# Kernel optimization log

Measured on AMD Instinct MI355X. Metric: run time of the kernel, lower is better.

## Reference

```python
"""Hybrid post-norm (DeepNorm) diffusion backbone over a flattened latent grid with a context prefix.

Layers alternate token mixers (layer i uses mixer i mod 2), each followed by a SwiGLU FFN:
  mixer 0: 2-D neighbourhood attention (min(8,ROWS) x 16 clamped window, learned per-head 2-D
           relative-position bias) where latent queries also see all context keys in the same softmax;
  mixer 1: multi-scale centred mean pooling (windows 2/4/8/16 on four channel groups, minus the
           token), per-group linear map and per-channel scale; context pooled as its own sequence.
Every sub-layer: x <- LayerNorm(alpha * x + gate * f(x * (1 + scale) + shift)), with (shift, scale, gate)
from SiLU(c) (latent) or SiLU(c_ctx) (context) through the layer's adaLN linear map.

Inputs:  x (BATCH, SEQ, D_MODEL), c (BATCH, D_MODEL), ctx (BATCH, CTX_LEN, D_MODEL), c_ctx (D_MODEL,)
         plus per-layer parameters (see setup_inputs).
Output:  latent stream (BATCH, SEQ, D_MODEL).
"""
import jax, jax.numpy as jnp
from jax import lax
import numpy as np

D_MODEL = 2048
BATCH = 4
SEQ = 4096
DEPTH = 4

CTX_LEN = 256
GRID_W = 64
N_MIXERS = 2
N_HEADS = 16
HEAD_DIM = D_MODEL // N_HEADS
WIN_ROWS = 8
WIN_COLS = 16
Q_COLS = 16
K_COLS = Q_COLS + WIN_COLS
POOL_WINDOWS = (2, 4, 8, 16)
N_POOL_GROUPS = len(POOL_WINDOWS)
POOL_GROUP = D_MODEL // N_POOL_GROUPS
D_FF = -(-8 * D_MODEL // (3 * 256)) * 256
N_ADA = 6
LN_EPS = 1e-5
DN_ALPHA = (2 * DEPTH) ** 0.25
DN_BETA = (8 * DEPTH) ** -0.25
N_NA_LAYERS = len([i for i in range(DEPTH) if i % N_MIXERS == 0])
N_POOL_LAYERS = DEPTH - N_NA_LAYERS


def layer_norm(x, g, b):
    xf = x.astype(jnp.float32)
    mu = xf.mean(-1, keepdims=True)
    var = jnp.square(xf - mu).mean(-1, keepdims=True)
    y = (xf - mu) * lax.rsqrt(var + LN_EPS) * g.astype(jnp.float32) + b.astype(jnp.float32)
    return y.astype(x.dtype)


def ada_params(cond, w, b):
    return jnp.split(jax.nn.silu(cond) @ w + b, N_ADA, axis=-1)


def modulate(x, shift, scale):
    return x * (1 + scale) + shift


def split_heads(t):
    return t.reshape(*t.shape[:-1], N_HEADS, HEAD_DIM)


def neighbourhood_attention(q, k, v, k_ctx, v_ctx, rpb):
    B, L = q.shape[0], q.shape[1]
    rows = L // GRID_W
    kr = min(WIN_ROWS, rows)
    n_cb = GRID_W // Q_COLS
    scale = HEAD_DIM ** -0.5
    q_col = np.arange(GRID_W).reshape(n_cb, Q_COLS)
    win_start = np.clip(q_col - WIN_COLS // 2, 0, GRID_W - WIN_COLS)
    band_start = np.clip(np.arange(n_cb) * Q_COLS - WIN_COLS // 2, 0, GRID_W - K_COLS)
    key_col_np = band_start[:, None] + np.arange(K_COLS)
    kc = key_col_np[:, None, :]
    col_ok = (kc >= win_start[:, :, None]) & (kc < win_start[:, :, None] + WIN_COLS)
    col_ok = jnp.asarray(col_ok)[:, :, None, :]
    dc_idx = jnp.asarray(np.clip(kc - q_col[:, :, None] + WIN_COLS - 1, 0, 2 * WIN_COLS - 2))[:, :, None, :]
    key_col = jnp.asarray(key_col_np)
    qg = q.reshape(B, rows, GRID_W, N_HEADS, HEAD_DIM)
    kg = k.reshape(B, rows, GRID_W, N_HEADS, HEAD_DIM)
    vg = v.reshape(B, rows, GRID_W, N_HEADS, HEAD_DIM)
    n_win = kr * K_COLS

    def row_block(r):
        r0 = jnp.clip(r - kr // 2, 0, rows - kr)
        q_blk = lax.dynamic_index_in_dim(qg, r, axis=1, keepdims=False).reshape(B, n_cb, Q_COLS, N_HEADS, HEAD_DIM)
        k_blk = lax.dynamic_slice_in_dim(kg, r0, kr, axis=1)[:, :, key_col]
        v_blk = lax.dynamic_slice_in_dim(vg, r0, kr, axis=1)[:, :, key_col]
        dr_idx = (r0 + jnp.arange(kr) - r + WIN_ROWS - 1)[None, None, :, None]
        bias = rpb[:, dr_idx, dc_idx]
        s_win = jnp.einsum('bjqhd,brjkhd->bhjqrk', q_blk, k_blk).astype(jnp.float32) * scale
        s_win = jnp.where(col_ok, s_win + bias.astype(jnp.float32), -jnp.inf)
        s_win = s_win.reshape(B, N_HEADS, n_cb, Q_COLS, n_win)
        s_ctx = jnp.einsum('bjqhd,bchd->bhjqc', q_blk, k_ctx).astype(jnp.float32) * scale
        p = jax.nn.softmax(jnp.concatenate([s_win, s_ctx], axis=-1), axis=-1).astype(v.dtype)
        p_win = p[..., :n_win].reshape(B, N_HEADS, n_cb, Q_COLS, kr, K_COLS)
        p_ctx = p[..., n_win:]
        o = (jnp.einsum('bhjqrk,brjkhd->bjqhd', p_win, v_blk)
             + jnp.einsum('bhjqc,bchd->bjqhd', p_ctx, v_ctx))
        return o.reshape(B, GRID_W, D_MODEL)

    o = lax.map(row_block, jnp.arange(rows))
    return jnp.moveaxis(o, 0, 1).reshape(B, L, D_MODEL)


def context_attention(q_ctx, k_ctx, v_ctx):
    B, C = q_ctx.shape[0], q_ctx.shape[1]
    s = jnp.einsum('bqhd,bkhd->bhqk', q_ctx, k_ctx).astype(jnp.float32) * HEAD_DIM ** -0.5
    p = jax.nn.softmax(s, axis=-1).astype(v_ctx.dtype)
    return jnp.einsum('bhqk,bkhd->bqhd', p, v_ctx).reshape(B, C, D_MODEL)


def multiscale_pool(h, w_pool, scale):
    B, L, _ = h.shape
    hf = h.astype(jnp.float32)
    csum = jnp.concatenate([jnp.zeros_like(hf[:, :1]), lax.cumsum(hf, axis=1)], axis=1)
    t = np.arange(L)
    groups = []
    for g, w in enumerate(POOL_WINDOWS):
        lo = np.clip(t - w // 2, 0, L)
        hi = np.clip(t - w // 2 + w, 0, L)
        sl = slice(g * POOL_GROUP, (g + 1) * POOL_GROUP)
        cg = csum[..., sl]
        mean = (cg[:, hi] - cg[:, lo]) / jnp.asarray(hi - lo, dtype=jnp.float32)[:, None]
        groups.append(mean - hf[..., sl])
    pooled = jnp.stack(groups, axis=2).astype(h.dtype)
    y = jnp.einsum('blgc,gcd->blgd', pooled, w_pool).reshape(B, L, D_MODEL)
    return y * scale


def swiglu(h, w_in, w_out):
    gate, up = jnp.split(h @ w_in, 2, axis=-1)
    return (jax.nn.silu(gate) * up) @ w_out


def setup_inputs(seed: int = 0) -> dict:
    key = jax.random.key(seed)
    ks = jax.random.split(key, 20)
    f32 = jnp.float32

    def nrm(k, shape, s):
        return jax.random.normal(k, shape, f32) * s

    v_scale = jnp.concatenate([jnp.ones((2 * D_MODEL,), f32), jnp.full((D_MODEL,), DN_BETA, f32)])
    return {
        "x": nrm(ks[0], (BATCH, SEQ, D_MODEL), 1.0),
        "c": nrm(ks[1], (BATCH, D_MODEL), 1.0),
        "ctx": nrm(ks[2], (BATCH, CTX_LEN, D_MODEL), 1.0),
        "c_ctx": nrm(ks[3], (D_MODEL,), 1.0),
        "ada_w": nrm(ks[4], (DEPTH, D_MODEL, N_ADA * D_MODEL), 0.5 * D_MODEL ** -0.5),
        "ada_b": nrm(ks[5], (DEPTH, N_ADA * D_MODEL), 0.02),
        "ln_mix_g": 1.0 + nrm(ks[6], (DEPTH, D_MODEL), 0.02),
        "ln_mix_b": nrm(ks[7], (DEPTH, D_MODEL), 0.02),
        "ln_ffn_g": 1.0 + nrm(ks[8], (DEPTH, D_MODEL), 0.02),
        "ln_ffn_b": nrm(ks[9], (DEPTH, D_MODEL), 0.02),
        "na_w_qkv": nrm(ks[10], (N_NA_LAYERS, D_MODEL, 3 * D_MODEL), D_MODEL ** -0.5) * v_scale,
        "na_w_o": nrm(ks[11], (N_NA_LAYERS, D_MODEL, D_MODEL), DN_BETA * D_MODEL ** -0.5),
        "na_rpb": nrm(ks[12], (N_NA_LAYERS, N_HEADS, 2 * WIN_ROWS - 1, 2 * WIN_COLS - 1), 0.1),
        "pool_w": nrm(ks[13], (N_POOL_LAYERS, N_POOL_GROUPS, POOL_GROUP, POOL_GROUP), DN_BETA * POOL_GROUP ** -0.5),
        "pool_scale": 1.0 + nrm(ks[14], (N_POOL_LAYERS, D_MODEL), 0.05),
        "ffn_w_in": nrm(ks[15], (DEPTH, D_MODEL, 2 * D_FF), D_MODEL ** -0.5),
        "ffn_w_out": nrm(ks[16], (DEPTH, D_FF, D_MODEL), DN_BETA * D_FF ** -0.5),
    }


def reference(x, c, ctx, c_ctx, ada_w, ada_b, ln_mix_g, ln_mix_b, ln_ffn_g, ln_ffn_b,
              na_w_qkv, na_w_o, na_rpb, pool_w, pool_scale, ffn_w_in, ffn_w_out):
    last_na = max(i for i in range(DEPTH) if i % N_MIXERS == 0)
    xc = ctx
    for i in range(DEPTH):
        use_na = i % N_MIXERS == 0
        j = i // N_MIXERS
        update_ctx = i < last_na
        sh1, sc1, g1, sh2, sc2, g2 = [m[:, None, :] for m in ada_params(c, ada_w[i], ada_b[i])]
        h = modulate(x, sh1, sc1)
        if update_ctx or use_na:
            csh1, csc1, cg1, csh2, csc2, cg2 = ada_params(c_ctx, ada_w[i], ada_b[i])
            hc = modulate(xc, csh1, csc1)
        if use_na:
            w_qkv = na_w_qkv[j]
            q, k, v = [split_heads(t) for t in jnp.split(h @ w_qkv, 3, axis=-1)]
            k_c, v_c = [split_heads(t) for t in jnp.split(hc @ w_qkv[:, D_MODEL:], 2, axis=-1)]
            y = neighbourhood_attention(q, k, v, k_c, v_c, na_rpb[j]) @ na_w_o[j]
            if update_ctx:
                q_c = split_heads(hc @ w_qkv[:, :D_MODEL])
                yc = context_attention(q_c, k_c, v_c) @ na_w_o[j]
        else:
            y = multiscale_pool(h, pool_w[j], pool_scale[j])
            if update_ctx:
                yc = multiscale_pool(hc, pool_w[j], pool_scale[j])
        x = layer_norm(DN_ALPHA * x + g1 * y, ln_mix_g[i], ln_mix_b[i])
        x = layer_norm(DN_ALPHA * x + g2 * swiglu(modulate(x, sh2, sc2), ffn_w_in[i], ffn_w_out[i]),
                       ln_ffn_g[i], ln_ffn_b[i])
        if update_ctx:
            xc = layer_norm(DN_ALPHA * xc + cg1 * yc, ln_mix_g[i], ln_mix_b[i])
            xc = layer_norm(DN_ALPHA * xc + cg2 * swiglu(modulate(xc, csh2, csc2), ffn_w_in[i], ffn_w_out[i]),
                            ln_ffn_g[i], ln_ffn_b[i])
    return x
```

## Files before the change

### kernel.hip

```cpp
#include <hip/hip_runtime.h>
#include <cstdio>
#include <cstdint>

#ifndef MK_ONE_LAUNCH
#define MK_ONE_LAUNCH 1
#endif

namespace pg8 {
#define PG8_LAS __attribute__((address_space(3)))
typedef unsigned short bf16_t;
typedef short bf16x8 __attribute__((ext_vector_type(8)));
typedef float f32x4 __attribute__((ext_vector_type(4)));
typedef unsigned u32x4 __attribute__((ext_vector_type(4)));
constexpr int BM = 256, BK = 64, HALF = 128, HTB = HALF * BK * 2  , STAGE_BYTES = 8 * HTB, NXCD = 8, WGM = 8;

__host__ __device__ __forceinline__ int lds_byte(int r, int c) { const int st = (r >> 4) * 2 + (c >> 5), rr = r & 15, cc = c & 31, ob = rr * 64 + cc * 2; return st * 1024 + (ob ^ (((ob >> 9) & 1) << 5)); }
__host__ __device__ __forceinline__ void stage_rc(int b, int& R, int& C) { const int st = b / 1024, sb = b % 1024, swz = sb ^ (((sb >> 9) & 1) << 5); R = (st >> 1) * 16 + swz / 64; C = (st & 1) * 32 + (swz % 64) / 2; }
__host__ __device__ __forceinline__ int perm32(int rho) { const int n = rho >> 4, i = rho & 15; return 8 * (i >> 2) + 4 * n + (i & 3); }

__device__ __forceinline__ int opaque_v(int v) { asm volatile("" : "+v"(v)); return v; }
__device__ __forceinline__ int opaque_s(int v) { asm volatile("" : "+s"(v)); return v; }
struct Unit { int pm, pn, ks; };
struct Gemm { const bf16_t* A; const bf16_t* Bt; int M, N, K, lda, ldb, grp_pn, grp_k; };

struct StaticOrder {
    int nM, nN, nwg, G, c;
    __host__ __device__ void init(int M, int N, int G_, int c_) { nM = M / BM; nN = N / BM; nwg = nM * nN; G = G_; c = c_; }
    __host__ __device__ bool next(int i, Unit& u) const {
        const long L = (long)i * G + c; if (L >= nwg) return false;
        int wgid = (int)L; { const int q = nwg / NXCD, r = nwg % NXCD, xcd = wgid % NXCD, off = wgid / NXCD; wgid = (xcd < r ? xcd * (q + 1) : r * (q + 1) + (xcd - r) * q) + off; }
        const int nig = WGM * nN, gid = wgid / nig, fm = gid * WGM, gsz = (nM - fm) < WGM ? (nM - fm) : WGM;
        u.pm = fm + ((wgid % nig) % gsz); u.pn = (wgid % nig) / gsz; u.ks = 0; return true;
    }
    __device__ __forceinline__ void a_ready(const Unit&) const {}
    __device__ __forceinline__ void done(const Unit&) const {}
};

struct SplitOrder {
    int pm0, nN, nsplit, nunits, G, c;
    __host__ __device__ void init(int pm0_, int nM, int nN_, int nsplit_, int G_, int c_) { pm0 = pm0_; nN = nN_; nsplit = nsplit_; nunits = nM * nN_ * nsplit_; G = G_; c = c_; }
    __host__ __device__ bool next(int i, Unit& u) const { const long L = (long)i * G + c; if (L >= nunits) return false; const int l = (int)L, tile = l / nsplit; u.ks = l % nsplit; u.pn = tile % nN; u.pm = pm0 + tile / nN; return true; }
    __device__ __forceinline__ void a_ready(const Unit&) const {}
    __device__ __forceinline__ void done(const Unit&) const {}
};

__device__ __forceinline__ unsigned cvt_pk_bf16(float lo, float hi) { unsigned r; asm volatile("v_cvt_pk_bf16_f32 %0, %1, %2" : "=v"(r) : "v"(lo), "v"(hi)); return r; }

struct EpiBf16 {
    static constexpr bool PERM = true, AFTER_DRAIN = false;
    bf16_t* O; int ldc;
    __device__ __forceinline__ void operator()(const f32x4 (&acc)[2][2][4][2], const Unit& u, int wr, int wc, int fr, int fq) const {
        const int row0 = u.pm * BM + wr * 64 + fr; const int col0 = u.pn * BM + wc * 32 + 8 * fq;
#pragma unroll
        for (int ai = 0; ai < 2; ++ai)
#pragma unroll
            for (int m = 0; m < 4; ++m) { bf16_t* rowp = O + (size_t)(row0 + ai * HALF + m * 16) * ldc + col0;
#pragma unroll
                for (int bj = 0; bj < 2; ++bj) { const f32x4 v0 = acc[ai][bj][m][0], v1 = acc[ai][bj][m][1];
                    u32x4 w; w.x = cvt_pk_bf16(v0[0], v0[1]); w.y = cvt_pk_bf16(v0[2], v0[3]); w.z = cvt_pk_bf16(v1[0], v1[1]); w.w = cvt_pk_bf16(v1[2], v1[3]);
                    *(u32x4*)(rowp + bj * HALF) = w; } }
    }
};
struct EpiSwiGLU {
    static constexpr bool PERM = true, AFTER_DRAIN = false;
    bf16_t* O; int ldc;
    __device__ __forceinline__ float act(float g, float u) const { return g * u * __builtin_amdgcn_rcpf(1.0f + __builtin_amdgcn_exp2f(g * -1.44269504089f)); }
    __device__ __forceinline__ void operator()(const f32x4 (&acc)[2][2][4][2], const Unit& u, int wr, int wc, int fr, int fq) const {
        const int row0 = u.pm * BM + wr * 64 + fr; const int col0 = u.pn * HALF + wc * 32 + 8 * fq;
#pragma unroll
        for (int ai = 0; ai < 2; ++ai)
#pragma unroll
            for (int m = 0; m < 4; ++m) { bf16_t* rowp = O + (size_t)(row0 + ai * HALF + m * 16) * ldc + col0;
                const f32x4 g0 = acc[ai][0][m][0], g1 = acc[ai][0][m][1], u0 = acc[ai][1][m][0], u1 = acc[ai][1][m][1];
                u32x4 w; w.x = cvt_pk_bf16(act(g0[0], u0[0]), act(g0[1], u0[1])); w.y = cvt_pk_bf16(act(g0[2], u0[2]), act(g0[3], u0[3]));
                w.z = cvt_pk_bf16(act(g1[0], u1[0]), act(g1[1], u1[1])); w.w = cvt_pk_bf16(act(g1[2], u1[2]), act(g1[3], u1[3]));
                *(u32x4*)rowp = w; }
    }
};
struct EpiRes {
    static constexpr bool PERM = false, AFTER_DRAIN = false;
    float* X; float* Xo; int ldx; const float* gate; int gate_stride; const float* colscale; float alpha;
    __device__ __forceinline__ void operator()(const f32x4 (&acc)[2][2][4][2], const Unit& u, int wr, int wc, int fr, int fq) const {
        const int row0 = u.pm * BM + wr * 64 + fr, col0 = u.pn * BM + wc * 32 + 4 * fq;
        const int cond = u.pm < 64 ? (u.pm >> 4) : 4;
        const float* gp = gate + (size_t)cond * gate_stride + col0;
        f32x4 gv[2][2];
#pragma unroll
        for (int bj = 0; bj < 2; ++bj)
#pragma unroll
            for (int n = 0; n < 2; ++n) { gv[bj][n] = *(const f32x4*)(gp + bj * HALF + n * 16); if (colscale) gv[bj][n] = gv[bj][n] * *(const f32x4*)(colscale + col0 + bj * HALF + n * 16); }
#pragma unroll
        for (int ai = 0; ai < 2; ++ai) {
            f32x4 xv[4][2][2];
#pragma unroll
            for (int m = 0; m < 4; ++m) { const float* rowp = X + (size_t)(row0 + ai * HALF + m * 16) * ldx + col0;
#pragma unroll
                for (int bj = 0; bj < 2; ++bj)
#pragma unroll
                    for (int n = 0; n < 2; ++n) xv[m][bj][n] = *(const f32x4*)(rowp + bj * HALF + n * 16); }
#pragma unroll
            for (int m = 0; m < 4; ++m) { float* rowo = Xo + (size_t)(row0 + ai * HALF + m * 16) * ldx + col0;
#pragma unroll
                for (int bj = 0; bj < 2; ++bj)
#pragma unroll
                    for (int n = 0; n < 2; ++n) *(f32x4*)(rowo + bj * HALF + n * 16) = xv[m][bj][n] * alpha + gv[bj][n] * acc[ai][bj][m][n]; }
            asm volatile("" ::: "memory"); }
    }
};

struct EpiPart {
    static constexpr bool PERM = false, AFTER_DRAIN = false;
    float* P; int ldp, pm_base; size_t slice_stride;
    __device__ __forceinline__ void operator()(const f32x4 (&acc)[2][2][4][2], const Unit& u, int wr, int wc, int fr, int fq) const {
        const int row0 = (u.pm - pm_base) * BM + wr * 64 + fr, col0 = u.pn * BM + wc * 32 + 4 * fq; float* base = P + (size_t)u.ks * slice_stride;
#pragma unroll
        for (int ai = 0; ai < 2; ++ai)
#pragma unroll
            for (int m = 0; m < 4; ++m) { float* rowp = base + (size_t)(row0 + ai * HALF + m * 16) * ldp + col0;
#pragma unroll
                for (int bj = 0; bj < 2; ++bj)
#pragma unroll
                    for (int n = 0; n < 2; ++n) *(f32x4*)(rowp + bj * HALF + n * 16) = acc[ai][bj][m][n]; }
    }
};

template <class Epi, class Sched, bool ALIGN_EPI = false, bool SP2 = false>
__device__ __forceinline__ void gemm_phase(PG8_LAS unsigned char* lds, const Gemm g, const Sched& S, const Epi& E) {
    const int tid = opaque_v(threadIdx.x), wid = __builtin_amdgcn_readfirstlane(tid >> 6), lane = tid & 63, wr = wid >> 2, wc = wid & 3, fr = lane & 15, fq = lane >> 4;
    const int K = g.K, nt = K / BK;
    unsigned voffA[2], voffB[2];
#pragma unroll
    for (int i = 0; i < 2; ++i) { int R, C; stage_rc(tid * 16 + i * 8192, R, C); const int Rb = Epi::PERM ? ((R & ~31) + perm32(R & 31)) : R;
        voffA[i] = (unsigned)(R * g.lda + C) * 2u; voffB[i] = (unsigned)(Rb * g.ldb + C) * 2u; }
    const size_t kstep = (size_t)(BK * 2);
    const size_t hstepA = (size_t)HALF * g.lda * 2, hstepB = (size_t)HALF * g.ldb * 2;
    const size_t tstepA = 2 * hstepA, tstepB = 2 * hstepB;
    const unsigned ldsw = (unsigned)wid * 1024u;
    const int aoff = lds_byte(wr * 64 + fr, fq * 8), boff = lds_byte(wc * 32 + fr, fq * 8);
#define PG8_SA(b, h) (((b) * 2 + (h)) * HTB)
#define PG8_SB(b, h) ((4 + (b) * 2 + (h)) * HTB)
#define PG8_STAGE(bufoff, gbase, voff) do { _Pragma("unroll") for (int _i = 0; _i < 2; ++_i) \
        __builtin_amdgcn_global_load_lds((const unsigned*)((const char*)(gbase) + (voff)[_i]), (PG8_LAS unsigned*)(lds + (bufoff) + ldsw + _i * 8192), 16, 0, 0); } while (0)
#define PG8_LDA(dst, b, h) do { _Pragma("unroll") for (int m = 0; m < 4; ++m) _Pragma("unroll") for (int k = 0; k < 2; ++k) dst[m][k] = *(const PG8_LAS bf16x8*)(lds + PG8_SA(b, h) + aoff + m * 2048 + k * 1024); } while (0)
#define PG8_LDB(dst, b, h) do { _Pragma("unroll") for (int n = 0; n < 2; ++n) _Pragma("unroll") for (int k = 0; k < 2; ++k) dst[n][k] = *(const PG8_LAS bf16x8*)(lds + PG8_SB(b, h) + boff + n * 2048 + k * 1024); } while (0)
#define PG8_MMA(ai, bj, At, Bt) do { __builtin_amdgcn_s_setprio(1); _Pragma("unroll") for (int m = 0; m < 4; ++m) _Pragma("unroll") for (int n = 0; n < 2; ++n) _Pragma("unroll") for (int k = 0; k < 2; ++k) \
        acc[ai][bj][m][n] = __builtin_amdgcn_mfma_f32_16x16x32_bf16(Bt[n][k], At[m][k], acc[ai][bj][m][n], 0, 0, 0); __builtin_amdgcn_s_setprio(0); } while (0)
#define PG8_WAIT_V(n) asm volatile("s_waitcnt vmcnt(" #n ")" ::: "memory")
#define PG8_WAIT_L(n) asm volatile("s_waitcnt lgkmcnt(" #n ")" ::: "memory")
#define PG8_BAR __builtin_amdgcn_s_barrier()
#define PG8_SCHED __builtin_amdgcn_sched_barrier(0)
#define PG8_AOF(u) ((size_t)(u).pm * tstepA + (size_t)(u).ks * (size_t)K * 2 + (g.grp_pn ? (size_t)((u).pn / g.grp_pn) * (size_t)g.grp_k * 2 : (size_t)0))
#define PG8_BOF(u) ((size_t)(u).pn * tstepB + (size_t)(u).ks * (size_t)K * 2)
    Unit cur, nxt; int ui = 0;
    if (!S.next(0, cur)) return;
    f32x4 acc[2][2][4][2];
#pragma unroll
    for (int a = 0; a < 2; ++a)
#pragma unroll
        for (int b = 0; b < 2; ++b)
#pragma unroll
            for (int m = 0; m < 4; ++m)
#pragma unroll
                for (int n = 0; n < 2; ++n) acc[a][b][m][n] = (f32x4){0.f, 0.f, 0.f, 0.f};
    bf16x8 At[4][2], B0[2][2], B1[2][2];
    const char* cA = (const char*)g.A + PG8_AOF(cur); const char* cB = (const char*)g.Bt + PG8_BOF(cur);
    S.a_ready(cur);
    if constexpr (SP2) {
        PG8_STAGE(PG8_SB(0, 0), cB, voffB); PG8_STAGE(PG8_SB(0, 1), cB + hstepB, voffB); PG8_STAGE(PG8_SA(0, 0), cA, voffA); PG8_STAGE(PG8_SA(0, 1), cA + hstepA, voffA);
        if (wr == 1) PG8_BAR;
        PG8_WAIT_V(2); PG8_BAR;
        PG8_STAGE(PG8_SB(1, 0), cB + kstep, voffB); PG8_STAGE(PG8_SA(1, 0), cA + kstep, voffA); PG8_STAGE(PG8_SB(1, 1), cB + hstepB + kstep, voffB);
        PG8_WAIT_V(6); PG8_BAR;
    } else {
        PG8_STAGE(PG8_SB(0, 0), cB, voffB); PG8_STAGE(PG8_SA(0, 0), cA, voffA); PG8_STAGE(PG8_SB(0, 1), cB + hstepB, voffB); PG8_STAGE(PG8_SA(0, 1), cA + hstepA, voffA);
        if (wr == 1) PG8_BAR;
        PG8_WAIT_V(4); PG8_BAR;
        PG8_STAGE(PG8_SB(1, 0), cB + kstep, voffB); PG8_STAGE(PG8_SA(1, 0), cA + kstep, voffA); PG8_STAGE(PG8_SB(1, 1), cB + hstepB + kstep, voffB);
        PG8_WAIT_V(6); PG8_BAR;
    }
    for (;;) {
        const bool has_next = S.next(ui + 1, nxt);
        const char* nA = has_next ? (const char*)g.A + PG8_AOF(nxt) : cA; const char* nB = has_next ? (const char*)g.Bt + PG8_BOF(nxt) : cB;
        for (int t = 0; t < nt; t += 2) {
            const bool last = (t == nt - 2);
            const char* a1 = cA + (size_t)(t + 1) * kstep;
            const char* a2 = last ? nA : cA + (size_t)(t + 2) * kstep; const char* b2 = last ? nB : cB + (size_t)(t + 2) * kstep;
            const char* a3 = a2 + kstep; const char* b3 = b2 + kstep;
            if (last && has_next) S.a_ready(nxt);
            if constexpr (SP2) {
            PG8_LDB(B0, 0, 0); PG8_LDB(B1, 0, 1); PG8_SCHED; PG8_LDA(At, 0, 0); PG8_STAGE(PG8_SA(1, 1), a1 + hstepA, voffA);
            PG8_WAIT_V(8); PG8_WAIT_L(0); PG8_BAR; PG8_MMA(0, 0, At, B0); PG8_MMA(0, 1, At, B1); PG8_BAR; PG8_SCHED;
            PG8_LDA(At, 0, 1); PG8_STAGE(PG8_SB(0, 0), b2, voffB); PG8_STAGE(PG8_SB(0, 1), b2 + hstepB, voffB); PG8_STAGE(PG8_SA(0, 0), a2, voffA);
            PG8_WAIT_V(8); PG8_WAIT_L(0); PG8_BAR; PG8_MMA(1, 0, At, B0); PG8_MMA(1, 1, At, B1); PG8_BAR; PG8_SCHED;
            PG8_LDB(B0, 1, 0); PG8_LDB(B1, 1, 1); PG8_SCHED; PG8_LDA(At, 1, 0); PG8_STAGE(PG8_SA(0, 1), a2 + hstepA, voffA);
            PG8_WAIT_V(8); PG8_WAIT_L(0); PG8_BAR; PG8_MMA(0, 0, At, B0); PG8_MMA(0, 1, At, B1); PG8_BAR; PG8_SCHED;
            PG8_LDA(At, 1, 1); PG8_STAGE(PG8_SB(1, 0), b3, voffB); PG8_STAGE(PG8_SB(1, 1), b3 + hstepB, voffB); PG8_STAGE(PG8_SA(1, 0), a3, voffA);
            PG8_WAIT_V(8); PG8_WAIT_L(0); PG8_BAR; PG8_MMA(1, 0, At, B0); PG8_MMA(1, 1, At, B1); PG8_BAR; PG8_SCHED;
            } else {
            PG8_LDB(B0, 0, 0); PG8_SCHED; PG8_LDA(At, 0, 0); PG8_STAGE(PG8_SA(1, 1), a1 + hstepA, voffA);
            PG8_WAIT_L(8); PG8_BAR; PG8_WAIT_L(0); PG8_MMA(0, 0, At, B0); PG8_BAR; PG8_SCHED;
            PG8_LDB(B1, 0, 1); PG8_STAGE(PG8_SB(0, 0), b2, voffB);
            PG8_BAR; PG8_WAIT_L(0); PG8_MMA(0, 1, At, B1); PG8_BAR;
            PG8_LDA(At, 0, 1); PG8_STAGE(PG8_SA(0, 0), a2, voffA);
            PG8_BAR; PG8_WAIT_L(0); PG8_MMA(1, 0, At, B0); PG8_BAR; PG8_SCHED;
            PG8_STAGE(PG8_SB(0, 1), b2 + hstepB, voffB);
            PG8_WAIT_V(6); PG8_BAR; PG8_MMA(1, 1, At, B1); PG8_BAR;
            PG8_LDB(B0, 1, 0); PG8_SCHED; PG8_LDA(At, 1, 0); PG8_STAGE(PG8_SA(0, 1), a2 + hstepA, voffA);
            PG8_WAIT_L(8); PG8_BAR; PG8_WAIT_L(0); PG8_MMA(0, 0, At, B0); PG8_BAR; PG8_SCHED;
            PG8_LDB(B1, 1, 1); PG8_STAGE(PG8_SB(1, 0), b3, voffB);
            PG8_BAR; PG8_WAIT_L(0); PG8_MMA(0, 1, At, B1); PG8_BAR;
            PG8_LDA(At, 1, 1); PG8_STAGE(PG8_SA(1, 0), a3, voffA);
            PG8_BAR; PG8_WAIT_L(0); PG8_MMA(1, 0, At, B0); PG8_BAR; PG8_SCHED;
            PG8_STAGE(PG8_SB(1, 1), b3 + hstepB, voffB);
            PG8_WAIT_V(6); PG8_BAR; PG8_MMA(1, 1, At, B1); PG8_BAR;
            }
        }
        if constexpr (ALIGN_EPI) { if (wr == 0) PG8_BAR; }
        if constexpr (!Epi::AFTER_DRAIN) { E(acc, cur, wr, wc, fr, fq); S.done(cur); }
        if (!has_next) break;
#pragma unroll
        for (int a = 0; a < 2; ++a)
#pragma unroll
            for (int b = 0; b < 2; ++b)
#pragma unroll
                for (int m = 0; m < 4; ++m)
#pragma unroll
                    for (int n = 0; n < 2; ++n) acc[a][b][m][n] = (f32x4){0.f, 0.f, 0.f, 0.f};
        cur = nxt; cA = nA; cB = nB; ++ui;
        if constexpr (ALIGN_EPI) { if (wr == 1) PG8_BAR; }
    }
    PG8_WAIT_V(0);
    if constexpr (!ALIGN_EPI) { if (wr == 0) PG8_BAR; }
    PG8_BAR;
#undef PG8_AOF
#undef PG8_BOF
#undef PG8_SA
#undef PG8_SB
#undef PG8_STAGE
#undef PG8_LDA
#undef PG8_LDB
#undef PG8_MMA
#undef PG8_WAIT_V
#undef PG8_WAIT_L
#undef PG8_BAR
#undef PG8_SCHED
}
}

constexpr int NWAVES = 8;
constexpr int D = 2048, BATCH = 4, SEQ = 4096, DEPTH = 4, CTXL = 256, GRIDW = 64, NH = 16, HD = 128;
constexpr int DFF = 5632, NADA = 6;
constexpr int ML = BATCH * SEQ;
constexpr int MC = BATCH * CTXL;
constexpr int MR = ML + MC;
constexpr int NCOND = BATCH + 1;
constexpr int ADAW = NADA * D;
constexpr float LN_EPS = 1e-5f;
constexpr float DN_ALPHA = 1.6817928305074290f;
constexpr float ATT_SCALE = 0.08838834764831845f;
constexpr int KSPLIT = 32;

constexpr size_t MiB = 1u << 20;
constexpr size_t WS_CTL = 0, CTL_ZERO_BYTES = 1 * MiB;
constexpr size_t WS_ADA = 1 * MiB;
constexpr size_t WS_PART = 2 * MiB;
constexpr size_t WS_WQKV = 34 * MiB;
constexpr size_t WS_WO = 82 * MiB;
constexpr size_t WS_WPOOL = 98 * MiB;
constexpr size_t WS_WIN = 102 * MiB;
constexpr size_t WS_WOUT = 278 * MiB;
constexpr size_t WS_X = 366 * MiB;
constexpr size_t WS_H = 502 * MiB;
constexpr size_t WS_QKV = 570 * MiB;
constexpr size_t WS_O = 774 * MiB;
constexpr size_t WS_ACT = 842 * MiB;
constexpr size_t WS_DUMX = 1030 * MiB;
constexpr size_t WS_DUMH = 1166 * MiB;
constexpr size_t WS_END = 1234 * MiB;
constexpr int CW_TMO = 0, CW_CODE = 1;
constexpr int CW_BAR = 4096;

constexpr int RING_OFF = 0, RING_BYTES = 131072;
constexpr int LDSCTL_OFF = RING_BYTES, MISC_OFF = LDSCTL_OFF + 320;
constexpr int LDS_BYTES = 147456;

#define GAS __attribute__((address_space(1)))
#define LAS __attribute__((address_space(3)))
typedef unsigned short bf16;
typedef unsigned v4u __attribute__((ext_vector_type(4)));
typedef unsigned v2u __attribute__((ext_vector_type(2)));
typedef float f32x4 __attribute__((ext_vector_type(4)));
typedef GAS unsigned gu32;
#define RLX_AGENT __ATOMIC_RELAXED, __HIP_MEMORY_SCOPE_AGENT
#define LDS_WAIT() asm volatile("s_waitcnt lgkmcnt(0)" ::: "memory")
#define VM_WAIT() asm volatile("s_waitcnt vmcnt(0)" ::: "memory")
__device__ __forceinline__ unsigned f2bf(float f) { unsigned u = __builtin_bit_cast(unsigned, f); return (u + 0x7fffu + ((u >> 16) & 1u)) >> 16; }
__device__ __forceinline__ unsigned pk2(float lo, float hi) { return f2bf(lo) | (f2bf(hi) << 16); }
__device__ __forceinline__ float bf_lo(unsigned w) { return __builtin_bit_cast(float, w << 16); }
__device__ __forceinline__ float bf_hi(unsigned w) { return __builtin_bit_cast(float, w & 0xffff0000u); }

#define XB_TMO      128
#define XB_XCNT(j)  (256  + 64 * (j))
#define XB_XSUB(j)  (1280 + 64 * (j))
#define XB_XGEN(j)  (2304 + 64 * (j))
#define XB_TOP      3328
#define XB_TOPGEN   3392
#define XCD_BAR_WORDS 3456
#define XB_SPIN_CAP (1u << 18)

__device__ __forceinline__ unsigned xb_ld(unsigned* p)              { return __hip_atomic_load(p, __ATOMIC_RELAXED, __HIP_MEMORY_SCOPE_AGENT); }
__device__ __forceinline__ unsigned xb_add(unsigned* p, unsigned v) { return __hip_atomic_fetch_add(p, v, __ATOMIC_RELAXED, __HIP_MEMORY_SCOPE_AGENT); }
__device__ __forceinline__ unsigned xb_xcc_id() { return (unsigned)__builtin_amdgcn_s_getreg((3 << 11) | 20) & 0xFu; }
#define XB_SPIN(cond, bar) do { unsigned _sp = 0; while (cond) { __builtin_amdgcn_s_sleep(1); \
    if ((++_sp & 255u) == 0u) { if (xb_ld(&(bar)[XB_TMO])) break; if (_sp > XB_SPIN_CAP) { atomicAdd(&(bar)[XB_TMO], 1u); break; } } } } while (0)

struct XcdBarrier { unsigned* bar; unsigned x; volatile LAS unsigned* st; };

__device__ __forceinline__ XcdBarrier xcd_barrier_post(unsigned* bar, volatile LAS unsigned* st) {
    XcdBarrier b; b.bar = bar; b.x = xb_xcc_id(); b.st = st;
    if (threadIdx.x == 0) (void)xb_add(&bar[XB_XCNT(b.x)], 1u);
    return b;
}
__device__ __forceinline__ void xcd_barrier_complete(unsigned* bar, unsigned x, unsigned& nloc, unsigned& nx) {
    const unsigned G = gridDim.x * gridDim.y * gridDim.z;
    unsigned sum, cnt, mine, sp = 0u;
    for (;;) {
        sum = 0u; cnt = 0u; mine = 0u;
#pragma unroll
        for (unsigned j = 0; j < 16; ++j) { const unsigned c = xb_ld(&bar[XB_XCNT(j)]); sum += c; cnt += (c > 0u) ? 1u : 0u; mine = (j == x) ? c : mine; }
        if (sum == G) break;
        __builtin_amdgcn_s_sleep(1);
        if ((++sp & 255u) == 0u) { if (xb_ld(&bar[XB_TMO])) break; if (sp > XB_SPIN_CAP) { atomicAdd(&bar[XB_TMO], 1u); break; } }
    }
    nloc = mine > 0u ? mine : 1u; nx = cnt > 0u ? cnt : 1u;
}
__device__ __forceinline__ void xcd_barrier(const XcdBarrier& b) {
    asm volatile("s_waitcnt vmcnt(0)" ::: "memory");
    __syncthreads();
    if (threadIdx.x == 0) {
        unsigned* bar = b.bar;
        __builtin_amdgcn_s_waitcnt(0);
        unsigned nloc = b.st[0], nx = b.st[1];
        if (nloc == 0u) { xcd_barrier_complete(bar, b.x, nloc, nx); b.st[0] = nloc; b.st[1] = nx; }
        const unsigned old = xb_add(&bar[XB_XSUB(b.x)], 1u);
        const unsigned gen = old / nloc;
        if (old + 1u == (gen + 1u) * nloc) {
            __builtin_amdgcn_fence(__ATOMIC_RELEASE, "agent");
            asm volatile("s_waitcnt vmcnt(0)" ::: "memory");
            const unsigned og = xb_add(&bar[XB_TOP], 1u);
            const unsigned tg = og / nx;
            if (og + 1u == (tg + 1u) * nx) xb_add(&bar[XB_TOPGEN], 1u);
            else XB_SPIN(xb_ld(&bar[XB_TOPGEN]) == tg, bar);
            __builtin_amdgcn_fence(__ATOMIC_ACQUIRE, "agent");
            xb_add(&bar[XB_XGEN(b.x)], 1u);
            asm volatile("s_waitcnt vmcnt(0)" ::: "memory");
        } else {
            XB_SPIN(xb_ld(&bar[XB_XGEN(b.x)]) == gen, bar);
            __builtin_amdgcn_fence(__ATOMIC_ACQUIRE, "agent");
            asm volatile("s_waitcnt vmcnt(0)" ::: "memory");
        }
    }
    __syncthreads();
}

struct Args {
    const float *x, *c, *ctx, *c_ctx, *ada_w, *ada_b, *ln_mix_g, *ln_mix_b, *ln_ffn_g, *ln_ffn_b, *na_w_qkv, *na_w_o, *na_rpb, *pool_w, *pool_scale, *ffn_w_in, *ffn_w_out;
    float* out; unsigned char* ws; int ph_lo, ph_hi;
};
struct Frame {
    LAS unsigned char* lds;
    volatile LAS unsigned* MISC;
    gu32* ctl;
    int tid, lane, wave;
    int vcu, G;
};

__device__ __forceinline__ float wave_sum(float v) {
#pragma unroll
    for (int o = 1; o < 64; o <<= 1) v += __shfl_xor(v, o);
    return v;
}
__device__ __forceinline__ float silu_f(float v) { return v / (1.0f + __expf(-v)); }

__device__ __forceinline__ void transpose_item(const float* W, int N, bf16* WT, int ldt, int drow0, LAS float* scr, int k0, int n0, int lane) {
#pragma unroll 8
    for (int i = 0; i < 32; ++i) { const int kk = 2 * i + (lane >> 5); scr[kk * 33 + (lane & 31)] = W[(size_t)(k0 + kk) * N + n0 + (lane & 31)]; }
    LDS_WAIT(); asm volatile("" ::: "memory");
    const int c = lane & 7;
#pragma unroll
    for (int j = 0; j < 4; ++j) { const int n = (lane >> 3) + 8 * j; const LAS float* s = scr + (8 * c) * 33 + n;
        v4u o; o.x = pk2(s[0 * 33], s[1 * 33]); o.y = pk2(s[2 * 33], s[3 * 33]); o.z = pk2(s[4 * 33], s[5 * 33]); o.w = pk2(s[6 * 33], s[7 * 33]);
        *(GAS v4u*)(WT + (size_t)(drow0 + n) * ldt + k0 + 8 * c) = o; }
    LDS_WAIT(); asm volatile("" ::: "memory");
}

__device__ __forceinline__ void p_convert_weights(Frame F, const Args& a) {
    F.tid = pg8::opaque_v(F.tid); F.lane = F.tid & 63; F.wave = pg8::opaque_s(F.wave); F.vcu = pg8::opaque_s(F.vcu); F.G = pg8::opaque_s(F.G);
    LAS float* scr = (LAS float*)(F.lds + RING_OFF + F.wave * 16384);
    const int gw = F.vcu * NWAVES + F.wave, NGW = F.G * NWAVES;
    unsigned char* ws = a.ws;
    constexpr int I_QKV = (D / 64) * (3 * D / 32), I_O = (D / 64) * (D / 32), I_POOL = (512 / 64) * (512 / 32), I_IN = (D / 64) * (2 * DFF / 32), I_OUT = (DFF / 64) * (D / 32);
    constexpr int T_QKV = 2 * I_QKV, T_O = 2 * I_O, T_POOL = 8 * I_POOL, T_IN = 4 * I_IN, T_OUT = 4 * I_OUT;
    constexpr int NITEMS = T_QKV + T_O + T_POOL + T_IN + T_OUT;
    for (int it = gw; it < NITEMS; it += NGW) {
        int r = it;
        if (r < T_QKV) { const int j = r / I_QKV, q = r % I_QKV, nblk = 3 * D / 32, kb = q / nblk, nb = q % nblk;
            transpose_item(a.na_w_qkv + (size_t)j * D * 3 * D, 3 * D, (bf16*)(ws + WS_WQKV) + (size_t)j * 3 * D * D, D, 32 * nb, scr, 64 * kb, 32 * nb, F.lane); continue; } r -= T_QKV;
        if (r < T_O) { const int j = r / I_O, q = r % I_O, nblk = D / 32, kb = q / nblk, nb = q % nblk;
            transpose_item(a.na_w_o + (size_t)j * D * D, D, (bf16*)(ws + WS_WO) + (size_t)j * D * D, D, 32 * nb, scr, 64 * kb, 32 * nb, F.lane); continue; } r -= T_O;
        if (r < T_POOL) { const int jg = r / I_POOL, q = r % I_POOL, nblk = 512 / 32, kb = q / nblk, nb = q % nblk;
            transpose_item(a.pool_w + (size_t)jg * 512 * 512, 512, (bf16*)(ws + WS_WPOOL) + (size_t)(jg >> 2) * D * 512, 512, (jg & 3) * 512 + 32 * nb, scr, 64 * kb, 32 * nb, F.lane); continue; } r -= T_POOL;
        if (r < T_IN) { const int l = r / I_IN, q = r % I_IN, nblk = 2 * DFF / 32, kb = q / nblk, nb = q % nblk; const int n0 = 32 * nb, bj = n0 / DFF, jj = n0 % DFF;
            transpose_item(a.ffn_w_in + (size_t)l * D * 2 * DFF, 2 * DFF, (bf16*)(ws + WS_WIN) + (size_t)l * 2 * DFF * D, D, 256 * (jj / 128) + 128 * bj + (jj % 128), scr, 64 * kb, n0, F.lane); continue; } r -= T_IN;
        { const int l = r / I_OUT, q = r % I_OUT, nblk = D / 32, kb = q / nblk, nb = q % nblk;
            transpose_item(a.ffn_w_out + (size_t)l * DFF * D, D, (bf16*)(ws + WS_WOUT) + (size_t)l * D * DFF, DFF, 32 * nb, scr, 64 * kb, 32 * nb, F.lane); }
    }
}
__device__ __forceinline__ void p_copy_x(Frame F, const Args& a) {
    F.tid = pg8::opaque_v(F.tid); F.lane = F.tid & 63; F.wave = pg8::opaque_s(F.wave); F.vcu = pg8::opaque_s(F.vcu); F.G = pg8::opaque_s(F.G);
    float* X = (float*)(a.ws + WS_X);
    const size_t n4l = (size_t)ML * D / 4, n4c = (size_t)MC * D / 4, stride = (size_t)F.G * 512;
    const f32x4* s0 = (const f32x4*)a.x; const f32x4* s1 = (const f32x4*)a.ctx; f32x4* d = (f32x4*)X;
    for (size_t i = (size_t)F.vcu * 512 + F.tid; i < n4l + n4c; i += stride) d[i] = i < n4l ? s0[i] : s1[i - n4l];
}
__device__ __forceinline__ void p_ada_partial(Frame F, const Args& a) {
    F.tid = pg8::opaque_v(F.tid); F.lane = F.tid & 63; F.wave = pg8::opaque_s(F.wave); F.vcu = pg8::opaque_s(F.vcu); F.G = pg8::opaque_s(F.G);
    LAS float* sc = (LAS float*)(F.lds + RING_OFF);
    float* PART = (float*)(a.ws + WS_PART);
    constexpr int NCC = ADAW / 2048, NITEMS = DEPTH * NCC * KSPLIT;
    for (int it = F.vcu; it < NITEMS; it += F.G) {
        const int kc = it % KSPLIT, cc = (it / KSPLIT) % NCC, l = it / (KSPLIT * NCC);
        __syncthreads();
        if (F.tid < NCOND * 64) { const int i = F.tid >> 6, k = kc * 64 + (F.tid & 63); const float v = i < BATCH ? a.c[i * D + k] : a.c_ctx[k]; sc[F.tid] = silu_f(v); }
        __syncthreads();
        const float* wp = a.ada_w + ((size_t)l * D + kc * 64) * ADAW + cc * 2048 + 4 * F.tid;
        f32x4 acc[NCOND];
#pragma unroll
        for (int i = 0; i < NCOND; ++i) acc[i] = (f32x4){0.f, 0.f, 0.f, 0.f};
#pragma unroll 8
        for (int k = 0; k < 64; ++k) { const f32x4 w = *(const f32x4*)(wp + (size_t)k * ADAW);
#pragma unroll
            for (int i = 0; i < NCOND; ++i) acc[i] += w * sc[i * 64 + k]; }
#pragma unroll
        for (int i = 0; i < NCOND; ++i) *(f32x4*)(PART + (((size_t)kc * DEPTH + l) * NCOND + i) * ADAW + cc * 2048 + 4 * F.tid) = acc[i];
    }
}
__device__ __forceinline__ void p_ada_reduce(Frame F, const Args& a) {
    F.tid = pg8::opaque_v(F.tid); F.lane = F.tid & 63; F.wave = pg8::opaque_s(F.wave); F.vcu = pg8::opaque_s(F.vcu); F.G = pg8::opaque_s(F.G);
    const float* PART = (const float*)(a.ws + WS_PART); float* ADA = (float*)(a.ws + WS_ADA);
    constexpr int N4 = DEPTH * NCOND * ADAW / 4;
    for (int i = F.vcu * 512 + F.tid; i < N4; i += F.G * 512) {
        const int col4 = i % (ADAW / 4), l = i / (NCOND * ADAW / 4);
        f32x4 s = *(const f32x4*)(a.ada_b + (size_t)l * ADAW + 4 * col4);
        for (int kc = 0; kc < KSPLIT; ++kc) s += *(const f32x4*)(PART + (size_t)kc * DEPTH * NCOND * ADAW + 4 * (size_t)i);
        *(f32x4*)(ADA + 4 * (size_t)i) = s;
    }
}
__device__ __forceinline__ void p_modulate(Frame F, const Args& a, int nrows, const float* ada_l, int sh_off, int sc_off) {
    F.tid = pg8::opaque_v(F.tid); F.lane = F.tid & 63; F.wave = pg8::opaque_s(F.wave); F.vcu = pg8::opaque_s(F.vcu); F.G = pg8::opaque_s(F.G);
    const float* X = (const float*)(a.ws + WS_X); bf16* H = (bf16*)(a.ws + WS_H);
    const int gw = F.vcu * NWAVES + F.wave, NGW = F.G * NWAVES;
    for (int r = gw; r < nrows; r += NGW) {
        const int cond = r < ML ? r / SEQ : BATCH; const float* ap = ada_l + (size_t)cond * ADAW;
#pragma unroll
        for (int j = 0; j < 8; ++j) { const int col = 4 * F.lane + 256 * j; const f32x4 v = *(const f32x4*)(X + (size_t)r * D + col), sh = *(const f32x4*)(ap + sh_off + col), sc = *(const f32x4*)(ap + sc_off + col);
            const f32x4 h = v * (sc + 1.0f) + sh; v2u o; o.x = pk2(h[0], h[1]); o.y = pk2(h[2], h[3]); *(v2u*)(H + (size_t)r * D + col) = o; }
    }
}
__device__ __forceinline__ void p_layernorm(Frame F, const Args& a, int nrows, const float* g, const float* b, float* outp, bf16* H, const float* ada_n, int sh_off, int sc_off, const float* part, const float* gate_c) {
    F.tid = pg8::opaque_v(F.tid); F.lane = F.tid & 63; F.wave = pg8::opaque_s(F.wave); F.vcu = pg8::opaque_s(F.vcu); F.G = pg8::opaque_s(F.G);
    const float* X = (const float*)(a.ws + WS_X);
    LAS float* LG = (LAS float*)(F.lds + RING_OFF); LAS float* LB = LG + D; LAS float* LH = LG + 2 * D;
    __syncthreads();
    for (int c = F.tid; c < D; c += NWAVES * 64) { const float gg = g[c], bb = b[c]; LG[c] = gg; LB[c] = bb;
        if (ada_n) {
#pragma unroll
            for (int cd = 0; cd < NCOND; ++cd) { const float sc1 = ada_n[(size_t)cd * ADAW + sc_off + c] + 1.0f, sh = ada_n[(size_t)cd * ADAW + sh_off + c]; LH[(cd * 2 + 0) * D + c] = gg * sc1; LH[(cd * 2 + 1) * D + c] = bb * sc1 + sh; } } }
    __syncthreads();
    const int gw = F.vcu * NWAVES + F.wave, NGW = F.G * NWAVES;
    const int per = ML / NGW;
    const int r_lo = gw * per; int nk = per; int extra = -1;
    if (nrows > ML && (gw & 1) == 0 && (gw >> 1) < MC) { extra = ML + (gw >> 1); ++nk; }
    if (NGW * per == ML) {
    f32x4 nx[8];
#pragma unroll
    for (int j = 0; j < 8; ++j) nx[j] = *(const f32x4*)(X + (size_t)r_lo * D + 4 * F.lane + 256 * j);
    for (int k = 0; k < nk; ++k) {
        const int r = k < per ? r_lo + k : extra;
        f32x4 v[8];
#pragma unroll
        for (int j = 0; j < 8; ++j) v[j] = nx[j];
        if (k + 1 < nk) { const int rn = k + 1 < per ? r_lo + k + 1 : extra;
#pragma unroll
            for (int j = 0; j < 8; ++j) nx[j] = *(const f32x4*)(X + (size_t)rn * D + 4 * F.lane + 256 * j); }
        if (part && r >= ML) { const float* pp = part + (size_t)(r - ML) * D + 4 * F.lane;
#pragma unroll
            for (int j = 0; j < 8; ++j) { const f32x4 ps = (*(const f32x4*)(pp + 256 * j) + *(const f32x4*)(pp + (size_t)MC * D + 256 * j)) + (*(const f32x4*)(pp + (size_t)2 * MC * D + 256 * j) + *(const f32x4*)(pp + (size_t)3 * MC * D + 256 * j));
                v[j] = v[j] * DN_ALPHA + *(const f32x4*)(gate_c + 4 * F.lane + 256 * j) * ps; } }
        float s = 0.f;
#pragma unroll
        for (int j = 0; j < 8; ++j) s += (v[j][0] + v[j][1]) + (v[j][2] + v[j][3]);
        const int cond = r < ML ? r / SEQ : BATCH;
        const float mean = wave_sum(s) * (1.f / D); float s2 = 0.f;
#pragma unroll
        for (int j = 0; j < 8; ++j) { v[j] = v[j] - mean; s2 += (v[j][0] * v[j][0] + v[j][1] * v[j][1]) + (v[j][2] * v[j][2] + v[j][3] * v[j][3]); }
        const float rstd = 1.f / sqrtf(wave_sum(s2) * (1.f / D) + LN_EPS);
        const LAS float* hgp = LH + (size_t)(cond * 2) * D + 4 * F.lane;
#pragma unroll
        for (int j = 0; j < 8; ++j) { const int col = 4 * F.lane + 256 * j; const f32x4 yh = v[j] * rstd;
            *(f32x4*)(outp + (size_t)r * D + col) = yh * *(const LAS f32x4*)(LG + col) + *(const LAS f32x4*)(LB + col);
            if (ada_n) { const f32x4 h = yh * *(const LAS f32x4*)(hgp + 256 * j) + *(const LAS f32x4*)(hgp + D + 256 * j);
                v2u o; o.x = pg8::cvt_pk_bf16(h[0], h[1]); o.y = pg8::cvt_pk_bf16(h[2], h[3]); *(v2u*)(H + (size_t)r * D + col) = o; } }
    } }
    __syncthreads();
}
__device__ __forceinline__ void p_pool(Frame F, const Args& a, int nrows, const float* ada_l) {
    F.tid = pg8::opaque_v(F.tid); F.lane = F.tid & 63; F.wave = pg8::opaque_s(F.wave); F.vcu = pg8::opaque_s(F.vcu); F.G = pg8::opaque_s(F.G);
    const float* X = (const float*)(a.ws + WS_X); bf16* P = (bf16*)(a.ws + WS_O);
    const int gw = F.vcu * NWAVES + F.wave, NGW = F.G * NWAVES;
    constexpr int RUN = 32;
    const int nitems = (nrows / RUN) * 8;
    for (int it = gw; it < nitems; it += NGW) {
        const int cs = it & 7, r0 = (it >> 3) * RUN;
        int base, t0, L, cond;
        if (r0 < ML) { cond = r0 / SEQ; base = cond * SEQ; t0 = r0 - base; L = SEQ; } else { const int q = r0 - ML; cond = BATCH; base = ML + (q / CTXL) * CTXL; t0 = q % CTXL; L = CTXL; }
        const int col = cs * 256 + 4 * F.lane; const int w = 2 << (cs >> 1), hw = w >> 1;
        const f32x4 sc1 = *(const f32x4*)(ada_l + (size_t)cond * ADAW + D + col) + 1.0f;
        const float* xb = X + (size_t)base * D + col;
        int lo = t0 - hw, hi = lo + w; lo = lo < 0 ? 0 : lo; hi = hi > L ? L : hi;
        f32x4 s = (f32x4){0.f, 0.f, 0.f, 0.f};
        for (int tt = lo; tt < hi; ++tt) s += *(const f32x4*)(xb + (size_t)tt * D);
#pragma unroll 4
        for (int i = 0; i < RUN; ++i) { const int t = t0 + i;
            int l2 = t - hw, h2 = l2 + w; const int lo_c = l2 < 0 ? 0 : l2, hi_c = h2 > L ? L : h2;
            const f32x4 xv = *(const f32x4*)(xb + (size_t)t * D);
            const f32x4 p = (s * (1.0f / (float)(hi_c - lo_c)) - xv) * sc1;
            v2u o; o.x = pk2(p[0], p[1]); o.y = pk2(p[2], p[3]); *(v2u*)(P + (size_t)(base + t) * D + col) = o;
            if (h2 < L) s += *(const f32x4*)(xb + (size_t)h2 * D);
            if (l2 >= 0) s -= *(const f32x4*)(xb + (size_t)l2 * D);
        }
    }
}
#define ATT_CHUNK(KEYPTR_EXPR, VALID_EXPR, BIAS_EXPR) do { \
    float s_[4]; v4u kk_[4][4]; \
    _Pragma("unroll") for (int e = 0; e < 4; ++e) { const bf16* kp_ = (KEYPTR_EXPR); _Pragma("unroll") for (int i = 0; i < 4; ++i) kk_[e][i] = *(const v4u*)(kp_ + 8 * i); } \
    _Pragma("unroll") for (int e = 0; e < 4; ++e) { float d_ = 0.f; \
        _Pragma("unroll") for (int i = 0; i < 4; ++i) { const v4u w_ = kk_[e][i]; \
            d_ += qf[8 * i + 0] * bf_lo(w_.x) + qf[8 * i + 1] * bf_hi(w_.x) + qf[8 * i + 2] * bf_lo(w_.y) + qf[8 * i + 3] * bf_hi(w_.y) \
                + qf[8 * i + 4] * bf_lo(w_.z) + qf[8 * i + 5] * bf_hi(w_.z) + qf[8 * i + 6] * bf_lo(w_.w) + qf[8 * i + 7] * bf_hi(w_.w); } \
        d_ += __shfl_xor(d_, 1); d_ += __shfl_xor(d_, 2); \
        s_[e] = (VALID_EXPR) ? d_ + (BIAS_EXPR) : -1e30f; } \
    const float cm_ = fmaxf(fmaxf(s_[0], s_[1]), fmaxf(s_[2], s_[3])); const float mn_ = fmaxf(m, cm_); const float rs_ = __expf(m - mn_); m = mn_; l *= rs_; \
    _Pragma("unroll") for (int i = 0; i < 32; ++i) acc[i] *= rs_; \
    _Pragma("unroll") for (int e = 0; e < 4; ++e) { const float p_ = (s_[e] > -1e29f) ? __expf(s_[e] - m) : 0.f; l += p_; const bf16* vp_ = (KEYPTR_EXPR) + D; \
        _Pragma("unroll") for (int i = 0; i < 4; ++i) { const v4u w_ = *(const v4u*)(vp_ + 8 * i); \
            acc[8 * i + 0] += p_ * bf_lo(w_.x); acc[8 * i + 1] += p_ * bf_hi(w_.x); acc[8 * i + 2] += p_ * bf_lo(w_.y); acc[8 * i + 3] += p_ * bf_hi(w_.y); \
            acc[8 * i + 4] += p_ * bf_lo(w_.z); acc[8 * i + 5] += p_ * bf_hi(w_.z); acc[8 * i + 6] += p_ * bf_lo(w_.w); acc[8 * i + 7] += p_ * bf_hi(w_.w); } } \
} while (0)

__device__ __forceinline__ void p_attention_valu(Frame F, const Args& a, const float* rpb, bool ctx_queries) {
    F.tid = pg8::opaque_v(F.tid); F.lane = F.tid & 63; F.wave = pg8::opaque_s(F.wave); F.vcu = pg8::opaque_s(F.vcu); F.G = pg8::opaque_s(F.G);
    const bf16* QKV = (const bf16*)(a.ws + WS_QKV); bf16* O = (bf16*)(a.ws + WS_O);
    const int gw = F.vcu * NWAVES + F.wave, NGW = F.G * NWAVES;
    const int q = F.lane >> 2, ds = F.lane & 3;
    constexpr int N_LAT = BATCH * 64 * 4 * NH, N_CTX = BATCH * (CTXL / 16) * NH;
    const int ntot = N_LAT + (ctx_queries ? N_CTX : 0);
    for (int u = gw; u < ntot; u += NGW) {
        const bool lat = u < N_LAT; int b, h, qrow, r = 0, j = 0, r0 = 0;
        if (lat) { h = u & 15; int t = u >> 4; j = t & 3; t >>= 2; r = t & 63; b = t >> 6; qrow = b * SEQ + r * GRIDW + j * 16 + q; r0 = r - 4; r0 = r0 < 0 ? 0 : (r0 > 56 ? 56 : r0); }
        else { int t = u - N_LAT; h = t & 15; t >>= 4; const int qb = t & 15; b = t >> 4; qrow = ML + b * CTXL + qb * 16 + q; }
        float qf[32], acc[32];
        { const bf16* qp = QKV + (size_t)qrow * (3 * D) + h * HD + ds * 32;
#pragma unroll
          for (int i = 0; i < 4; ++i) { const v4u w = *(const v4u*)(qp + 8 * i);
              qf[8 * i + 0] = bf_lo(w.x) * ATT_SCALE; qf[8 * i + 1] = bf_hi(w.x) * ATT_SCALE; qf[8 * i + 2] = bf_lo(w.y) * ATT_SCALE; qf[8 * i + 3] = bf_hi(w.y) * ATT_SCALE;
              qf[8 * i + 4] = bf_lo(w.z) * ATT_SCALE; qf[8 * i + 5] = bf_hi(w.z) * ATT_SCALE; qf[8 * i + 6] = bf_lo(w.w) * ATT_SCALE; qf[8 * i + 7] = bf_hi(w.w) * ATT_SCALE; } }
#pragma unroll
        for (int i = 0; i < 32; ++i) acc[i] = 0.f;
        float m = -1e30f, l = 0.f;
        const bf16* kc_base = QKV + (size_t)(ML + b * CTXL) * (3 * D) + D + h * HD + ds * 32;
        for (int k0 = 0; k0 < CTXL; k0 += 4) { ATT_CHUNK(kc_base + (size_t)(k0 + e) * (3 * D), true, 0.f); }
        if (lat) {
            const int qcol = j * 16 + q; int wst = qcol - 8; wst = wst < 0 ? 0 : (wst > 48 ? 48 : wst);
            int bs = j * 16 - 8; bs = bs < 0 ? 0 : (bs > 32 ? 32 : bs);
            const float* rp = rpb + (size_t)h * 15 * 31;
            for (int i = 0; i < 8; ++i) {
                const bf16* krow = QKV + (size_t)(b * SEQ + (r0 + i) * GRIDW + bs) * (3 * D) + D + h * HD + ds * 32;
                const float* rpi = rp + (r0 + i - r + 7) * 31;
                for (int c4 = 0; c4 < 32; c4 += 4) {
#define ATT_KC (bs + c4 + e)
#define ATT_DC (ATT_KC - qcol + 15)
                    ATT_CHUNK(krow + (size_t)(c4 + e) * (3 * D), (ATT_KC >= wst && ATT_KC < wst + 16), rpi[ATT_DC < 0 ? 0 : (ATT_DC > 30 ? 30 : ATT_DC)]);
#undef ATT_KC
#undef ATT_DC
                }
            }
        }
        const float inv = 1.0f / l;
        bf16* op = O + (size_t)qrow * D + h * HD + ds * 32;
#pragma unroll
        for (int i = 0; i < 4; ++i) { v4u w; w.x = pk2(acc[8 * i + 0] * inv, acc[8 * i + 1] * inv); w.y = pk2(acc[8 * i + 2] * inv, acc[8 * i + 3] * inv);
            w.z = pk2(acc[8 * i + 4] * inv, acc[8 * i + 5] * inv); w.w = pk2(acc[8 * i + 6] * inv, acc[8 * i + 7] * inv); *(v4u*)(op + 8 * i) = w; }
    }
}

typedef short att_s4 __attribute__((ext_vector_type(4)));
typedef short att_s8 __attribute__((ext_vector_type(8)));
constexpr int ATT_TAB_OFF = 65536;
__device__ __forceinline__ void p_attention_mfma(Frame F, const Args& a, const float* rpb, bool ctx_queries) {
    F.tid = pg8::opaque_v(F.tid); F.lane = F.tid & 63; F.wave = pg8::opaque_s(F.wave); F.vcu = pg8::opaque_s(F.vcu); F.G = pg8::opaque_s(F.G);
    const bf16* QKV = (const bf16*)(a.ws + WS_QKV); bf16* O = (bf16*)(a.ws + WS_O);
    LAS unsigned char* lds = F.lds + RING_OFF;
    LAS float* tab = (LAS float*)(lds + ATT_TAB_OFF);
    const int tid = F.tid, lane = F.lane, wave = F.wave, i16 = lane & 15, g = lane >> 4;
    constexpr int NU_LAT = BATCH * NH * 32, NU_CTX = BATCH * NH * 2;
    constexpr float L2E = 1.44269504089f, C1 = ATT_SCALE * L2E;
    const int nu = NU_LAT + (ctx_queries ? NU_CTX : 0);
    const int ch = tid & 15, key0 = tid >> 4;
    const int kw = key0 * 256 + ((ch ^ (key0 & 15)) * 16), vw = 16384 + key0 * 256 + (((ch >> 1) ^ (key0 & 7)) * 32) + (ch & 1) * 16;
    for (int u = F.vcu; u < nu; u += F.G) {
        const bool lat = u < NU_LAT;
        int b, h, qrow, r_w = 0, j = 0, kr_lo = 0, nlat = 0;
        if (lat) { const int rp = u & 31; h = (u >> 5) & 15; b = u >> 9; r_w = 2 * rp + (wave >> 2); j = wave & 3; qrow = b * SEQ + r_w * GRIDW + j * 16 + i16;
            int lo = 2 * rp - 4; lo = lo < 0 ? 0 : (lo > 56 ? 56 : lo); int hi = 2 * rp - 3; hi = hi < 0 ? 0 : (hi > 56 ? 56 : hi); kr_lo = lo; nlat = hi + 8 - lo; }
        else { const int t = u - NU_LAT; h = (t >> 1) & 15; b = t >> 5; qrow = ML + b * CTXL + (t & 1) * 128 + wave * 16 + i16; }
        int r0w = r_w - 4; r0w = r0w < 0 ? 0 : (r0w > 56 ? 56 : r0w);
        const int ntiles = nlat + CTXL / 64;
        const size_t hoff = (size_t)h * HD + ch * 8;
        __syncthreads();
        if (lat && tid < 15 * 31) tab[tid] = rpb[(size_t)h * 15 * 31 + tid] * L2E;
        att_s8 qf[4];
        { const bf16* qp = QKV + (size_t)qrow * (3 * D) + h * HD + 8 * g;
#pragma unroll
          for (int st = 0; st < 4; ++st) qf[st] = *(const att_s8*)(qp + 32 * st); }
        f32x4 o[8];
#pragma unroll
        for (int dt = 0; dt < 8; ++dt) o[dt] = (f32x4){0.f, 0.f, 0.f, 0.f};
        float m = -1e30f, lsum = 0.f;
        const int qcol = j * 16 + i16; int wst = qcol - 8; wst = wst < 0 ? 0 : (wst > 48 ? 48 : wst);
        int bs = j * 16 - 8; bs = bs < 0 ? 0 : (bs > 32 ? 32 : bs);
        const int rel = bs + 4 * g - wst, dcb = bs + 4 * g - qcol + 15;
        v4u stg[4];
#define ATT_ROW0(t) ((t) < nlat ? (size_t)(b * SEQ + (kr_lo + (t)) * GRIDW) : (size_t)(ML + b * CTXL + ((t) - nlat) * 64))
#define ATT_LOAD(t) do { const bf16* src_ = QKV + (ATT_ROW0(t) + key0) * (3 * D) + D + hoff; \
            stg[0] = *(const v4u*)src_; stg[1] = *(const v4u*)(src_ + (size_t)32 * 3 * D); stg[2] = *(const v4u*)(src_ + D); stg[3] = *(const v4u*)(src_ + (size_t)32 * 3 * D + D); } while (0)
#define ATT_WRITE(buf) do { LAS unsigned char* d_ = lds + (buf) * 32768; *(LAS v4u*)(d_ + kw) = stg[0]; *(LAS v4u*)(d_ + kw + 8192) = stg[1]; *(LAS v4u*)(d_ + vw) = stg[2]; *(LAS v4u*)(d_ + vw + 8192) = stg[3]; } while (0)
        ATT_LOAD(0); ATT_WRITE(0);
        __syncthreads();
        for (int t = 0; t < ntiles; ++t) {
            if (t + 1 < ntiles) ATT_LOAD(t + 1);
            const bool tl = t < nlat; const int kr = kr_lo + t;
            const bool active = !tl || (kr >= r0w && kr <= r0w + 7);
            if (active) {
                LAS unsigned char* kb = lds + (t & 1) * 32768;
                const int nst = tl ? 1 : 2;
                for (int st = 0; st < nst; ++st) {
                    const int koff = tl ? bs : 32 * st;
                    f32x4 s0 = (f32x4){0.f, 0.f, 0.f, 0.f}, s1 = (f32x4){0.f, 0.f, 0.f, 0.f};
                    { const int key = koff + i16, sw = key & 15; LAS unsigned char* kp = kb + key * 256;
#pragma unroll
                      for (int sp = 0; sp < 4; ++sp) { const int off = ((4 * sp + g) ^ sw) * 16;
                          const att_s8 k0 = *(LAS att_s8*)(kp + off), k1 = *(LAS att_s8*)(kp + 4096 + off);
                          s0 = __builtin_amdgcn_mfma_f32_16x16x32_bf16(k0, qf[sp], s0, 0, 0, 0); s1 = __builtin_amdgcn_mfma_f32_16x16x32_bf16(k1, qf[sp], s1, 0, 0, 0); } }
                    float tv[8]; float tmax = -1e30f;
                    if (tl) { LAS float* tr = tab + (kr - r_w + 7) * 31;
#pragma unroll
                        for (int e = 0; e < 8; ++e) { const int x = (e >> 2) * 16 + (e & 3); const bool valid = (unsigned)(rel + x) < 16u; int dc = dcb + x; dc = dc < 0 ? 0 : (dc > 30 ? 30 : dc);
                            const float sv = (e < 4 ? s0[e & 3] : s1[e & 3]) * C1 + tr[dc]; tv[e] = valid ? sv : -1e30f; tmax = fmaxf(tmax, tv[e]); } }
                    else {
#pragma unroll
                        for (int e = 0; e < 8; ++e) { tv[e] = (e < 4 ? s0[e & 3] : s1[e & 3]) * C1; tmax = fmaxf(tmax, tv[e]); } }
                    tmax = fmaxf(tmax, __shfl_xor(tmax, 16)); tmax = fmaxf(tmax, __shfl_xor(tmax, 32));
                    const float mn = fmaxf(m, tmax);
                    if (!__all(mn == m)) { const float al = __builtin_amdgcn_exp2f(m - mn); lsum *= al;
#pragma unroll
                        for (int dt = 0; dt < 8; ++dt) o[dt] = o[dt] * al; }
                    m = mn;
                    float p[8];
#pragma unroll
                    for (int e = 0; e < 8; ++e) { p[e] = tv[e] > -1e29f ? __builtin_amdgcn_exp2f(tv[e] - m) : 0.f; lsum += p[e]; }
                    union { att_s8 v; unsigned w[4]; } pf;
                    pf.w[0] = pg8::cvt_pk_bf16(p[0], p[1]); pf.w[1] = pg8::cvt_pk_bf16(p[2], p[3]); pf.w[2] = pg8::cvt_pk_bf16(p[4], p[5]); pf.w[3] = pg8::cvt_pk_bf16(p[6], p[7]);
                    { const int swv = 4 * (g & 1) + (i16 >> 2); LAS unsigned char* vp = kb + 16384 + (koff + 4 * g + (i16 >> 2)) * 256 + (i16 & 3) * 8;
#pragma unroll
                      for (int dt = 0; dt < 8; ++dt) { const int off = (dt ^ swv) * 32;
                          const att_s4 va = __builtin_amdgcn_ds_read_tr16_b64_v4i16((LAS att_s4*)(vp + off)), vb = __builtin_amdgcn_ds_read_tr16_b64_v4i16((LAS att_s4*)(vp + 4096 + off));
                          const att_s8 vf = __builtin_shufflevector(va, vb, 0, 1, 2, 3, 4, 5, 6, 7);
                          o[dt] = __builtin_amdgcn_mfma_f32_16x16x32_bf16(vf, pf.v, o[dt], 0, 0, 0); } }
                }
            }
            if (t + 1 < ntiles) ATT_WRITE((t + 1) & 1);
            __syncthreads();
        }
#undef ATT_ROW0
#undef ATT_LOAD
#undef ATT_WRITE
        lsum += __shfl_xor(lsum, 16); lsum += __shfl_xor(lsum, 32);
        const float inv = 1.0f / lsum;
        bf16* op = O + (size_t)qrow * D + h * HD + 4 * g;
#pragma unroll
        for (int dt = 0; dt < 8; ++dt) { v2u w; w.x = pg8::cvt_pk_bf16(o[dt][0] * inv, o[dt][1] * inv); w.y = pg8::cvt_pk_bf16(o[dt][2] * inv, o[dt][3] * inv); *(v2u*)(op + 16 * dt) = w; }
    }
    __syncthreads();
}

constexpr int NPHASE = 3 + 7 * DEPTH;
__global__ void __launch_bounds__(NWAVES * 64, 2) fwd(Args args) {
    extern __shared__ __attribute__((aligned(16))) unsigned char lds[];
    Frame F;
    F.lds = (LAS unsigned char*)lds;
    F.MISC = (volatile LAS unsigned*)(F.lds + MISC_OFF);
    F.tid = threadIdx.x; F.lane = F.tid & 63; F.wave = __builtin_amdgcn_readfirstlane(F.tid >> 6);
    F.G = gridDim.x; { const int bx = blockIdx.x; F.vcu = (F.G % 8 == 0) ? (bx % 8) * (F.G / 8) + bx / 8 : bx; }
    unsigned char* ws = args.ws;
    F.ctl = (gu32*)(ws + WS_CTL);
    for (int u = F.tid; u < (LDS_BYTES - LDSCTL_OFF) / 4; u += NWAVES * 64) ((LAS unsigned*)(F.lds + LDSCTL_OFF))[u] = 0u;
    __syncthreads();
    const int lo = args.ph_lo, hi = args.ph_hi;
    const bool multi = (hi - lo) > 1;
    XcdBarrier bar; bar.bar = (unsigned*)(F.ctl + CW_BAR); bar.x = 0; bar.st = nullptr;
    if (multi) bar = xcd_barrier_post((unsigned*)(F.ctl + CW_BAR), F.MISC + 8);
#define IN(k) (lo <= (k) && (k) < hi)
#define SEAM(k) do { if (IN((k) + 1)) xcd_barrier(bar); } while (0)

    float* const X = (float*)(ws + WS_X);
    const float* const ADA = (const float*)(ws + WS_ADA);
    bf16* const H = (bf16*)(ws + WS_H);

#ifndef PROBE_ID
#define PROBE_ID 0
#endif
#define NREP(id) ((PROBE_ID) == (id) ? 2 : 1)
    float* const XDUM = (float*)(ws + WS_DUMX); bf16* const HDUM = (bf16*)(ws + WS_DUMH);
    if (IN(0)) { for (int rep = 0; rep < NREP(1); ++rep) { p_ada_partial(F, args); __syncthreads(); p_convert_weights(F, args); p_copy_x(F, args); } SEAM(0); }
    if (IN(1)) { p_ada_reduce(F, args); SEAM(1); }
    if (IN(2)) { p_modulate(F, args, MR, ADA, 0, D); SEAM(2); }

    for (int l = 0; l < DEPTH; ++l) {
        const int pb = 3 + 7 * l;
        const bool use_na = (l & 1) == 0; const int j = l >> 1;
        const int rows = l < 2 ? MR : ML;
        const float* ada_l = ADA + (size_t)l * NCOND * ADAW;
        if (use_na) {
            if (IN(pb + 0)) {
                for (int rep = 0; rep < NREP(2); ++rep) {
                pg8::Gemm g{H, (const bf16*)(ws + WS_WQKV) + (size_t)j * 3 * D * D, MR, 3 * D, D, D, D, 0, 0}; pg8::StaticOrder S; S.init(MR, 3 * D, pg8::opaque_s(F.G), pg8::opaque_s((int)blockIdx.x));
                pg8::EpiBf16 E{(bf16*)(ws + WS_QKV), 3 * D};
                pg8::gemm_phase<pg8::EpiBf16, pg8::StaticOrder, true, true>(F.lds + RING_OFF, g, S, E); }
                SEAM(pb + 0);
            }
            if (IN(pb + 1)) { for (int rep = 0; rep < NREP(3); ++rep) p_attention_mfma(F, args, args.na_rpb + (size_t)j * NH * 15 * 31, l == 0); SEAM(pb + 1); }
        } else {
            if (IN(pb + 0)) { for (int rep = 0; rep < NREP(4); ++rep) p_pool(F, args, rows, ada_l); SEAM(pb + 0); }
        }
        float* const PARTC = (float*)(ws + WS_PART);
        const bool ctx_split_mix = (l == 0);
        const bool ctx_split_ffn = (l < 2);
        const float* gate_ctx = ada_l + (size_t)BATCH * ADAW;
        if (IN(pb + 2)) {
            for (int rep = 0; rep < NREP(5); ++rep) {
            const int mrows = use_na ? ML : rows;
            pg8::Gemm g; pg8::EpiRes E{X, rep == NREP(5) - 1 ? X : XDUM, D, ada_l + 2 * D, ADAW, nullptr, DN_ALPHA};
            if (use_na) g = pg8::Gemm{(const bf16*)(ws + WS_O), (const bf16*)(ws + WS_WO) + (size_t)j * D * D, mrows, D, D, D, D, 0, 0};
            else { g = pg8::Gemm{(const bf16*)(ws + WS_O), (const bf16*)(ws + WS_WPOOL) + (size_t)j * D * 512, mrows, D, 512, D, 512, 2, 512}; E.colscale = args.pool_scale + (size_t)j * D; }
            pg8::StaticOrder S; S.init(mrows, D, pg8::opaque_s(F.G), pg8::opaque_s((int)blockIdx.x));
            pg8::gemm_phase<pg8::EpiRes, pg8::StaticOrder, true, true>(F.lds + RING_OFF, g, S, E);
            if (ctx_split_mix) {
                pg8::Gemm gc{(const bf16*)(ws + WS_O), (const bf16*)(ws + WS_WO) + (size_t)j * D * D, MR, D, D / 4, D, D, 0, 0}; pg8::SplitOrder Sc; Sc.init(ML / 256, MC / 256, D / 256, 4, pg8::opaque_s(F.G), pg8::opaque_s((int)blockIdx.x));
                pg8::EpiPart Ec{PARTC, D, ML / 256, (size_t)MC * D};
                pg8::gemm_phase<pg8::EpiPart, pg8::SplitOrder, true, true>(F.lds + RING_OFF, gc, Sc, Ec); } }
            SEAM(pb + 2);
        }
        if (IN(pb + 3)) { for (int rep = 0; rep < NREP(6); ++rep) { const bool fin = rep == NREP(6) - 1;
            p_layernorm(F, args, rows, args.ln_mix_g + (size_t)l * D, args.ln_mix_b + (size_t)l * D, fin ? X : XDUM, fin ? H : HDUM, ada_l, 3 * D, 4 * D, ctx_split_mix ? PARTC : nullptr, gate_ctx + 2 * D); } SEAM(pb + 3); }
        if (IN(pb + 4)) {
            for (int rep = 0; rep < NREP(7); ++rep) {
            pg8::Gemm g{H, (const bf16*)(ws + WS_WIN) + (size_t)l * 2 * DFF * D, rows, 2 * DFF, D, D, D, 0, 0}; pg8::StaticOrder S; S.init(rows, 2 * DFF, pg8::opaque_s(F.G), pg8::opaque_s((int)blockIdx.x));
            pg8::EpiSwiGLU E{(bf16*)(ws + WS_ACT), DFF};
            pg8::gemm_phase<pg8::EpiSwiGLU, pg8::StaticOrder, true, true>(F.lds + RING_OFF, g, S, E); }
            SEAM(pb + 4);
        }
        if (IN(pb + 5)) {
            for (int rep = 0; rep < NREP(8); ++rep) {
            pg8::Gemm g{(const bf16*)(ws + WS_ACT), (const bf16*)(ws + WS_WOUT) + (size_t)l * D * DFF, ML, D, DFF, DFF, DFF, 0, 0}; pg8::StaticOrder S; S.init(ML, D, pg8::opaque_s(F.G), pg8::opaque_s((int)blockIdx.x));
            pg8::EpiRes E{X, rep == NREP(8) - 1 ? X : XDUM, D, ada_l + 5 * D, ADAW, nullptr, DN_ALPHA};
            pg8::gemm_phase<pg8::EpiRes, pg8::StaticOrder, true, true>(F.lds + RING_OFF, g, S, E);
            if (ctx_split_ffn) {
                pg8::Gemm gc{(const bf16*)(ws + WS_ACT), (const bf16*)(ws + WS_WOUT) + (size_t)l * D * DFF, MR, D, DFF / 4, DFF, DFF, 0, 0}; pg8::SplitOrder Sc; Sc.init(ML / 256, MC / 256, D / 256, 4, pg8::opaque_s(F.G), pg8::opaque_s((int)blockIdx.x));
                pg8::EpiPart Ec{PARTC, D, ML / 256, (size_t)MC * D};
                pg8::gemm_phase<pg8::EpiPart, pg8::SplitOrder, true, true>(F.lds + RING_OFF, gc, Sc, Ec); } }
            SEAM(pb + 5);
        }
        if (IN(pb + 6)) {
            const bool last = (l == DEPTH - 1);
            const int nrows = l < 2 ? MR : ML;
            for (int rep = 0; rep < NREP(6); ++rep) { const bool fin = rep == NREP(6) - 1;
            p_layernorm(F, args, nrows, args.ln_ffn_g + (size_t)l * D, args.ln_ffn_b + (size_t)l * D, fin ? (last ? args.out : X) : XDUM, fin ? H : HDUM, last ? nullptr : ada_l + (size_t)NCOND * ADAW, 0, D,
                        ctx_split_ffn ? PARTC : nullptr, gate_ctx + 5 * D); }
            if (!last) SEAM(pb + 6);
        }
    }
#undef IN
#undef SEAM
}

extern "C" void kernel_launch(void* const* d_in, const int* in_sizes, int n_in, void* d_out, int out_size, void* d_ws, size_t ws_size, hipStream_t stream) {
    static int grid = 0;
    if (grid == 0) {
        if (n_in != 17 || out_size != ML * D || ws_size < WS_END) { fprintf(stderr, "kernel_launch: unexpected shapes (n_in %d, out %d, ws %zu); nothing launched\n", n_in, out_size, ws_size); grid = -1; return; }
        int dev = 0, cus = 0, per_cu = 0;
        if (hipGetDevice(&dev) != hipSuccess || hipDeviceGetAttribute(&cus, hipDeviceAttributeMultiprocessorCount, dev) != hipSuccess) { grid = -1; return; }
        if (hipFuncSetAttribute((const void*)fwd, hipFuncAttributeMaxDynamicSharedMemorySize, LDS_BYTES) != hipSuccess) { fprintf(stderr, "kernel_launch: hipFuncSetAttribute failed\n"); grid = -1; return; }
        if (hipOccupancyMaxActiveBlocksPerMultiprocessor(&per_cu, (const void*)fwd, NWAVES * 64, LDS_BYTES) != hipSuccess || per_cu < 1)
            fprintf(stderr, "kernel_launch: note: occupancy query reports %d workgroups per CU\n", per_cu);
        (void)hipGetLastError();
        grid = cus;
    }
    if (grid < 0) return;
    if (hipMemsetAsync((char*)d_ws + WS_CTL, 0, CTL_ZERO_BYTES, stream) != hipSuccess) { fprintf(stderr, "kernel_launch: memset failed\n"); return; }
    Args a{};
    a.x = (const float*)d_in[0]; a.c = (const float*)d_in[1]; a.ctx = (const float*)d_in[2]; a.c_ctx = (const float*)d_in[3]; a.ada_w = (const float*)d_in[4]; a.ada_b = (const float*)d_in[5];
    a.ln_mix_g = (const float*)d_in[6]; a.ln_mix_b = (const float*)d_in[7]; a.ln_ffn_g = (const float*)d_in[8]; a.ln_ffn_b = (const float*)d_in[9];
    a.na_w_qkv = (const float*)d_in[10]; a.na_w_o = (const float*)d_in[11]; a.na_rpb = (const float*)d_in[12]; a.pool_w = (const float*)d_in[13]; a.pool_scale = (const float*)d_in[14];
    a.ffn_w_in = (const float*)d_in[15]; a.ffn_w_out = (const float*)d_in[16];
    a.out = (float*)d_out; a.ws = (unsigned char*)d_ws;
#if MK_ONE_LAUNCH
    a.ph_lo = 0; a.ph_hi = NPHASE;
    hipLaunchKernelGGL(fwd, dim3(grid), dim3(NWAVES * 64), LDS_BYTES, stream, a);
#else
    for (int p = 0; p < NPHASE; ++p) {
        const int l = (p - 3) / 7, s = (p - 3) % 7;
        if (p >= 3 && (l & 1) == 1 && s == 1) continue;
        a.ph_lo = p; a.ph_hi = p + 1;
        hipLaunchKernelGGL(fwd, dim3(grid), dim3(NWAVES * 64), LDS_BYTES, stream, a);
    }
#endif
    const hipError_t le = hipPeekAtLastError();
    if (le != hipSuccess) fprintf(stderr, "kernel_launch: launch failed: %s\n", hipGetErrorName(le));
}
```

Baseline: 6.660 ms.

## Prefetch weight transposes, triple-buffer attention loads, drop x copy, reorder FFN tiles

Several independent changes. The weight-conversion loop now issues vectorized global loads for the next transpose item while the current one is stored, and the neighbourhood attention loop keeps three register staging buffers so global K/V loads run several tiles ahead. The initial copy of x and ctx into the workspace is removed: layer-0 modulate, the residual epilogue and the layernorm read the original inputs directly. The FFN-out GEMM uses a row-major tile order inside each group. These aim to hide memory latency and cut an extra pass over x, in exchange for more register pressure and extra special-case branches.

```diff
diff --git a/kernel.hip b/kernel.hip
--- a/kernel.hip
+++ b/kernel.hip
@@ -24,13 +24,13 @@
 struct Gemm { const bf16_t* A; const bf16_t* Bt; int M, N, K, lda, ldb, grp_pn, grp_k; };
 
 struct StaticOrder {
-    int nM, nN, nwg, G, c;
+    int nM, nN, nwg, G, c, rowmajor = 0;
     __host__ __device__ void init(int M, int N, int G_, int c_) { nM = M / BM; nN = N / BM; nwg = nM * nN; G = G_; c = c_; }
     __host__ __device__ bool next(int i, Unit& u) const {
         const long L = (long)i * G + c; if (L >= nwg) return false;
         int wgid = (int)L; { const int q = nwg / NXCD, r = nwg % NXCD, xcd = wgid % NXCD, off = wgid / NXCD; wgid = (xcd < r ? xcd * (q + 1) : r * (q + 1) + (xcd - r) * q) + off; }
         const int nig = WGM * nN, gid = wgid / nig, fm = gid * WGM, gsz = (nM - fm) < WGM ? (nM - fm) : WGM;
-        u.pm = fm + ((wgid % nig) % gsz); u.pn = (wgid % nig) / gsz; u.ks = 0; return true;
+        const int k = wgid % nig; if (rowmajor) { u.pm = fm + k / nN; u.pn = k % nN; } else { u.pm = fm + (k % gsz); u.pn = k / gsz; } u.ks = 0; return true;
     }
     __device__ __forceinline__ void a_ready(const Unit&) const {}
     __device__ __forceinline__ void done(const Unit&) const {}
@@ -79,7 +79,7 @@
 };
 struct EpiRes {
     static constexpr bool PERM = false, AFTER_DRAIN = false;
-    float* X; float* Xo; int ldx; const float* gate; int gate_stride; const float* colscale; float alpha;
+    const float* X; float* Xo; int ldx; const float* gate; int gate_stride; const float* colscale; float alpha;
     __device__ __forceinline__ void operator()(const f32x4 (&acc)[2][2][4][2], const Unit& u, int wr, int wc, int fr, int fq) const {
         const int row0 = u.pm * BM + wr * 64 + fr, col0 = u.pn * BM + wc * 32 + 4 * fq;
         const int cond = u.pm < 64 ? (u.pm >> 4) : 4;
@@ -382,38 +382,52 @@
 }
 __device__ __forceinline__ float silu_f(float v) { return v / (1.0f + __expf(-v)); }
 
-__device__ __forceinline__ void transpose_item(const float* W, int N, bf16* WT, int ldt, int drow0, LAS float* scr, int k0, int n0, int lane) {
-#pragma unroll 8
-    for (int i = 0; i < 32; ++i) { const int kk = 2 * i + (lane >> 5); scr[kk * 33 + (lane & 31)] = W[(size_t)(k0 + kk) * N + n0 + (lane & 31)]; }
+struct TrItem { const float* W; bf16* WT; int N, ldt; };
+__device__ __forceinline__ void tr_load(const TrItem& t, f32x4 (&ld)[8], int lane) {
+    const int kk = lane >> 3, n4 = (lane & 7) * 4;
+#pragma unroll
+    for (int i = 0; i < 8; ++i) ld[i] = *(const f32x4*)(t.W + (size_t)(8 * i + kk) * t.N + n4);
+}
+__device__ __forceinline__ void tr_store(const TrItem& t, const f32x4 (&ld)[8], LAS float* scr, int lane) {
+    const int kk = lane >> 3, n4 = (lane & 7) * 4;
+#pragma unroll
+    for (int i = 0; i < 8; ++i) { LAS float* d = scr + (8 * i + kk) * 33 + n4; d[0] = ld[i][0]; d[1] = ld[i][1]; d[2] = ld[i][2]; d[3] = ld[i][3]; }
     LDS_WAIT(); asm volatile("" ::: "memory");
     const int c = lane & 7;
 #pragma unroll
     for (int j = 0; j < 4; ++j) { const int n = (lane >> 3) + 8 * j; const LAS float* s = scr + (8 * c) * 33 + n;
-        v4u o; o.x = pk2(s[0 * 33], s[1 * 33]); o.y = pk2(s[2 * 33], s[3 * 33]); o.z = pk2(s[4 * 33], s[5 * 33]); o.w = pk2(s[6 * 33], s[7 * 33]);
-        *(GAS v4u*)(WT + (size_t)(drow0 + n) * ldt + k0 + 8 * c) = o; }
+        v4u o; o.x = pg8::cvt_pk_bf16(s[0 * 33], s[1 * 33]); o.y = pg8::cvt_pk_bf16(s[2 * 33], s[3 * 33]); o.z = pg8::cvt_pk_bf16(s[4 * 33], s[5 * 33]); o.w = pg8::cvt_pk_bf16(s[6 * 33], s[7 * 33]);
+        *(GAS v4u*)(t.WT + (size_t)n * t.ldt + 8 * c) = o; }
     LDS_WAIT(); asm volatile("" ::: "memory");
 }
-
+__device__ __forceinline__ TrItem tr_decode(const Args& a, int it) {
+    unsigned char* ws = a.ws;
+    constexpr int I_QKV = (D / 64) * (3 * D / 32), I_O = (D / 64) * (D / 32), I_POOL = (512 / 64) * (512 / 32), I_IN = (D / 64) * (2 * DFF / 32), I_OUT = (DFF / 64) * (D / 32);
+    constexpr int T_QKV = 2 * I_QKV, T_O = 2 * I_O, T_POOL = 8 * I_POOL, T_IN = 4 * I_IN;
+    const float* W; bf16* WT; int N, ldt, drow0, k0, n0; int r = it;
+    if (r < T_QKV) { const int j = r / I_QKV, q = r % I_QKV, nblk = 3 * D / 32; k0 = 64 * (q / nblk); n0 = 32 * (q % nblk); W = a.na_w_qkv + (size_t)j * D * 3 * D; N = 3 * D; WT = (bf16*)(ws + WS_WQKV) + (size_t)j * 3 * D * D; ldt = D; drow0 = n0; }
+    else if ((r -= T_QKV) < T_O) { const int j = r / I_O, q = r % I_O, nblk = D / 32; k0 = 64 * (q / nblk); n0 = 32 * (q % nblk); W = a.na_w_o + (size_t)j * D * D; N = D; WT = (bf16*)(ws + WS_WO) + (size_t)j * D * D; ldt = D; drow0 = n0; }
+    else if ((r -= T_O) < T_POOL) { const int jg = r / I_POOL, q = r % I_POOL, nblk = 512 / 32; k0 = 64 * (q / nblk); n0 = 32 * (q % nblk);
+        W = a.pool_w + (size_t)jg * 512 * 512; N = 512; WT = (bf16*)(ws + WS_WPOOL) + (size_t)(jg >> 2) * D * 512; ldt = 512; drow0 = (jg & 3) * 512 + n0; }
+    else if ((r -= T_POOL) < T_IN) { const int l = r / I_IN, q = r % I_IN, nblk = 2 * DFF / 32; k0 = 64 * (q / nblk); n0 = 32 * (q % nblk); const int bj = n0 / DFF, jj = n0 % DFF;
+        W = a.ffn_w_in + (size_t)l * D * 2 * DFF; N = 2 * DFF; WT = (bf16*)(ws + WS_WIN) + (size_t)l * 2 * DFF * D; ldt = D; drow0 = 256 * (jj / 128) + 128 * bj + (jj % 128); }
+    else { r -= T_IN; const int l = r / I_OUT, q = r % I_OUT, nblk = D / 32; k0 = 64 * (q / nblk); n0 = 32 * (q % nblk); W = a.ffn_w_out + (size_t)l * DFF * D; N = D; WT = (bf16*)(ws + WS_WOUT) + (size_t)l * D * DFF; ldt = DFF; drow0 = n0; }
+    TrItem t; t.W = W + (size_t)k0 * N + n0; t.WT = WT + (size_t)drow0 * ldt + k0; t.N = N; t.ldt = ldt; return t;
+}
 __device__ __forceinline__ void p_convert_weights(Frame F, const Args& a) {
     F.tid = pg8::opaque_v(F.tid); F.lane = F.tid & 63; F.wave = pg8::opaque_s(F.wave); F.vcu = pg8::opaque_s(F.vcu); F.G = pg8::opaque_s(F.G);
     LAS float* scr = (LAS float*)(F.lds + RING_OFF + F.wave * 16384);
     const int gw = F.vcu * NWAVES + F.wave, NGW = F.G * NWAVES;
-    unsigned char* ws = a.ws;
-    constexpr int I_QKV = (D / 64) * (3 * D / 32), I_O = (D / 64) * (D / 32), I_POOL = (512 / 64) * (512 / 32), I_IN = (D / 64) * (2 * DFF / 32), I_OUT = (DFF / 64) * (D / 32);
-    constexpr int T_QKV = 2 * I_QKV, T_O = 2 * I_O, T_POOL = 8 * I_POOL, T_IN = 4 * I_IN, T_OUT = 4 * I_OUT;
-    constexpr int NITEMS = T_QKV + T_O + T_POOL + T_IN + T_OUT;
+    constexpr int NITEMS = 2 * (D / 64) * (3 * D / 32) + 2 * (D / 64) * (D / 32) + 8 * (512 / 64) * (512 / 32) + 4 * (D / 64) * (2 * DFF / 32) + 4 * (DFF / 64) * (D / 32);
+    if (gw >= NITEMS) return;
+    TrItem cur = tr_decode(a, gw); f32x4 lc[8], ln[8]; tr_load(cur, lc, F.lane);
     for (int it = gw; it < NITEMS; it += NGW) {
-        int r = it;
-        if (r < T_QKV) { const int j = r / I_QKV, q = r % I_QKV, nblk = 3 * D / 32, kb = q / nblk, nb = q % nblk;
-            transpose_item(a.na_w_qkv + (size_t)j * D * 3 * D, 3 * D, (bf16*)(ws + WS_WQKV) + (size_t)j * 3 * D * D, D, 32 * nb, scr, 64 * kb, 32 * nb, F.lane); continue; } r -= T_QKV;
-        if (r < T_O) { const int j = r / I_O, q = r % I_O, nblk = D / 32, kb = q / nblk, nb = q % nblk;
-            transpose_item(a.na_w_o + (size_t)j * D * D, D, (bf16*)(ws + WS_WO) + (size_t)j * D * D, D, 32 * nb, scr, 64 * kb, 32 * nb, F.lane); continue; } r -= T_O;
-        if (r < T_POOL) { const int jg = r / I_POOL, q = r % I_POOL, nblk = 512 / 32, kb = q / nblk, nb = q % nblk;
-            transpose_item(a.pool_w + (size_t)jg * 512 * 512, 512, (bf16*)(ws + WS_WPOOL) + (size_t)(jg >> 2) * D * 512, 512, (jg & 3) * 512 + 32 * nb, scr, 64 * kb, 32 * nb, F.lane); continue; } r -= T_POOL;
-        if (r < T_IN) { const int l = r / I_IN, q = r % I_IN, nblk = 2 * DFF / 32, kb = q / nblk, nb = q % nblk; const int n0 = 32 * nb, bj = n0 / DFF, jj = n0 % DFF;
-            transpose_item(a.ffn_w_in + (size_t)l * D * 2 * DFF, 2 * DFF, (bf16*)(ws + WS_WIN) + (size_t)l * 2 * DFF * D, D, 256 * (jj / 128) + 128 * bj + (jj % 128), scr, 64 * kb, n0, F.lane); continue; } r -= T_IN;
-        { const int l = r / I_OUT, q = r % I_OUT, nblk = D / 32, kb = q / nblk, nb = q % nblk;
-            transpose_item(a.ffn_w_out + (size_t)l * DFF * D, D, (bf16*)(ws + WS_WOUT) + (size_t)l * D * DFF, DFF, 32 * nb, scr, 64 * kb, 32 * nb, F.lane); }
+        const bool more = it + NGW < NITEMS; TrItem nxt = cur;
+        if (more) { nxt = tr_decode(a, it + NGW); tr_load(nxt, ln, F.lane); }
+        tr_store(cur, lc, scr, F.lane);
+        cur = nxt;
+#pragma unroll
+        for (int i = 0; i < 8; ++i) lc[i] = ln[i];
     }
 }
 __device__ __forceinline__ void p_copy_x(Frame F, const Args& a) {
@@ -458,18 +472,19 @@
 }
 __device__ __forceinline__ void p_modulate(Frame F, const Args& a, int nrows, const float* ada_l, int sh_off, int sc_off) {
     F.tid = pg8::opaque_v(F.tid); F.lane = F.tid & 63; F.wave = pg8::opaque_s(F.wave); F.vcu = pg8::opaque_s(F.vcu); F.G = pg8::opaque_s(F.G);
-    const float* X = (const float*)(a.ws + WS_X); bf16* H = (bf16*)(a.ws + WS_H);
+    bf16* H = (bf16*)(a.ws + WS_H);
     const int gw = F.vcu * NWAVES + F.wave, NGW = F.G * NWAVES;
     for (int r = gw; r < nrows; r += NGW) {
-        const int cond = r < ML ? r / SEQ : BATCH; const float* ap = ada_l + (size_t)cond * ADAW;
-#pragma unroll
-        for (int j = 0; j < 8; ++j) { const int col = 4 * F.lane + 256 * j; const f32x4 v = *(const f32x4*)(X + (size_t)r * D + col), sh = *(const f32x4*)(ap + sh_off + col), sc = *(const f32x4*)(ap + sc_off + col);
+        const int cond = r < ML ? r / SEQ : BATCH; const float* ap = ada_l + (size_t)cond * ADAW; const float* xr = r < ML ? a.x + (size_t)r * D : a.ctx + (size_t)(r - ML) * D;
+#pragma unroll
+        for (int j = 0; j < 8; ++j) { const int col = 4 * F.lane + 256 * j; const f32x4 v = *(const f32x4*)(xr + col), sh = *(const f32x4*)(ap + sh_off + col), sc = *(const f32x4*)(ap + sc_off + col);
             const f32x4 h = v * (sc + 1.0f) + sh; v2u o; o.x = pk2(h[0], h[1]); o.y = pk2(h[2], h[3]); *(v2u*)(H + (size_t)r * D + col) = o; }
     }
 }
-__device__ __forceinline__ void p_layernorm(Frame F, const Args& a, int nrows, const float* g, const float* b, float* outp, bf16* H, const float* ada_n, int sh_off, int sc_off, const float* part, const float* gate_c) {
+__device__ __forceinline__ void p_layernorm(Frame F, const Args& a, int nrows, const float* g, const float* b, float* outp, bf16* H, const float* ada_n, int sh_off, int sc_off, const float* part, const float* gate_c, const float* xc_in) {
     F.tid = pg8::opaque_v(F.tid); F.lane = F.tid & 63; F.wave = pg8::opaque_s(F.wave); F.vcu = pg8::opaque_s(F.vcu); F.G = pg8::opaque_s(F.G);
     const float* X = (const float*)(a.ws + WS_X);
+    const float* XC = xc_in ? xc_in - (size_t)ML * D : X;
     LAS float* LG = (LAS float*)(F.lds + RING_OFF); LAS float* LB = LG + D; LAS float* LH = LG + 2 * D;
     __syncthreads();
     for (int c = F.tid; c < D; c += NWAVES * 64) { const float gg = g[c], bb = b[c]; LG[c] = gg; LB[c] = bb;
@@ -492,7 +507,7 @@
         for (int j = 0; j < 8; ++j) v[j] = nx[j];
         if (k + 1 < nk) { const int rn = k + 1 < per ? r_lo + k + 1 : extra;
 #pragma unroll
-            for (int j = 0; j < 8; ++j) nx[j] = *(const f32x4*)(X + (size_t)rn * D + 4 * F.lane + 256 * j); }
+            for (int j = 0; j < 8; ++j) nx[j] = *(const f32x4*)((rn >= ML ? XC : X) + (size_t)rn * D + 4 * F.lane + 256 * j); }
         if (part && r >= ML) { const float* pp = part + (size_t)(r - ML) * D + 4 * F.lane;
 #pragma unroll
             for (int j = 0; j < 8; ++j) { const f32x4 ps = (*(const f32x4*)(pp + 256 * j) + *(const f32x4*)(pp + (size_t)MC * D + 256 * j)) + (*(const f32x4*)(pp + (size_t)2 * MC * D + 256 * j) + *(const f32x4*)(pp + (size_t)3 * MC * D + 256 * j));
@@ -640,58 +655,57 @@
         const int qcol = j * 16 + i16; int wst = qcol - 8; wst = wst < 0 ? 0 : (wst > 48 ? 48 : wst);
         int bs = j * 16 - 8; bs = bs < 0 ? 0 : (bs > 32 ? 32 : bs);
         const int rel = bs + 4 * g - wst, dcb = bs + 4 * g - qcol + 15;
-        v4u stg[4];
+        v4u stgA[4], stgB[4], stgC[4];
 #define ATT_ROW0(t) ((t) < nlat ? (size_t)(b * SEQ + (kr_lo + (t)) * GRIDW) : (size_t)(ML + b * CTXL + ((t) - nlat) * 64))
-#define ATT_LOAD(t) do { const bf16* src_ = QKV + (ATT_ROW0(t) + key0) * (3 * D) + D + hoff; \
+#define ATT_LOAD(t, stg) do { const bf16* src_ = QKV + (ATT_ROW0(t) + key0) * (3 * D) + D + hoff; \
             stg[0] = *(const v4u*)src_; stg[1] = *(const v4u*)(src_ + (size_t)32 * 3 * D); stg[2] = *(const v4u*)(src_ + D); stg[3] = *(const v4u*)(src_ + (size_t)32 * 3 * D + D); } while (0)
-#define ATT_WRITE(buf) do { LAS unsigned char* d_ = lds + (buf) * 32768; *(LAS v4u*)(d_ + kw) = stg[0]; *(LAS v4u*)(d_ + kw + 8192) = stg[1]; *(LAS v4u*)(d_ + vw) = stg[2]; *(LAS v4u*)(d_ + vw + 8192) = stg[3]; } while (0)
-        ATT_LOAD(0); ATT_WRITE(0);
+#define ATT_WRITE(buf, stg) do { LAS unsigned char* d_ = lds + (buf) * 32768; *(LAS v4u*)(d_ + kw) = stg[0]; *(LAS v4u*)(d_ + kw + 8192) = stg[1]; *(LAS v4u*)(d_ + vw) = stg[2]; *(LAS v4u*)(d_ + vw + 8192) = stg[3]; } while (0)
+#define ATT_COMPUTE(t) do { \
+            const bool tl = (t) < nlat; const int kr = kr_lo + (t); \
+            const bool active = !tl || (kr >= r0w && kr <= r0w + 7); \
+            if (active) { \
+                LAS unsigned char* kb = lds + ((t) & 1) * 32768; \
+                const int nst = tl ? 1 : 2; \
+                for (int st = 0; st < nst; ++st) { \
+                    const int koff = tl ? bs : 32 * st; \
+                    f32x4 s0 = (f32x4){0.f, 0.f, 0.f, 0.f}, s1 = (f32x4){0.f, 0.f, 0.f, 0.f}; \
+                    { const int key = koff + i16, sw = key & 15; LAS unsigned char* kp = kb + key * 256; \
+                      _Pragma("unroll") for (int sp = 0; sp < 4; ++sp) { const int off = ((4 * sp + g) ^ sw) * 16; \
+                          const att_s8 k0 = *(LAS att_s8*)(kp + off), k1 = *(LAS att_s8*)(kp + 4096 + off); \
+                          s0 = __builtin_amdgcn_mfma_f32_16x16x32_bf16(k0, qf[sp], s0, 0, 0, 0); s1 = __builtin_amdgcn_mfma_f32_16x16x32_bf16(k1, qf[sp], s1, 0, 0, 0); } } \
+                    float tv[8]; float tmax = -1e30f; \
+                    if (tl) { LAS float* tr = tab + (kr - r_w + 7) * 31; \
+                        _Pragma("unroll") for (int e = 0; e < 8; ++e) { const int x = (e >> 2) * 16 + (e & 3); const bool valid = (unsigned)(rel + x) < 16u; int dc = dcb + x; dc = dc < 0 ? 0 : (dc > 30 ? 30 : dc); \
+                            const float sv = (e < 4 ? s0[e & 3] : s1[e & 3]) * C1 + tr[dc]; tv[e] = valid ? sv : -1e30f; tmax = fmaxf(tmax, tv[e]); } } \
+                    else { \
+                        _Pragma("unroll") for (int e = 0; e < 8; ++e) { tv[e] = (e < 4 ? s0[e & 3] : s1[e & 3]) * C1; tmax = fmaxf(tmax, tv[e]); } } \
+                    tmax = fmaxf(tmax, __shfl_xor(tmax, 16)); tmax = fmaxf(tmax, __shfl_xor(tmax, 32)); \
+                    const float mn = fmaxf(m, tmax); \
+                    if (!__all(mn == m)) { const float al = __builtin_amdgcn_exp2f(m - mn); lsum *= al; \
+                        _Pragma("unroll") for (int dt = 0; dt < 8; ++dt) o[dt] = o[dt] * al; } \
+                    m = mn; \
+                    float p[8]; \
+                    _Pragma("unroll") for (int e = 0; e < 8; ++e) { p[e] = tv[e] > -1e29f ? __builtin_amdgcn_exp2f(tv[e] - m) : 0.f; lsum += p[e]; } \
+                    union { att_s8 v; unsigned w[4]; } pf; \
+                    pf.w[0] = pg8::cvt_pk_bf16(p[0], p[1]); pf.w[1] = pg8::cvt_pk_bf16(p[2], p[3]); pf.w[2] = pg8::cvt_pk_bf16(p[4], p[5]); pf.w[3] = pg8::cvt_pk_bf16(p[6], p[7]); \
+                    { const int swv = 4 * (g & 1) + (i16 >> 2); LAS unsigned char* vp = kb + 16384 + (koff + 4 * g + (i16 >> 2)) * 256 + (i16 & 3) * 8; \
+                      _Pragma("unroll") for (int dt = 0; dt < 8; ++dt) { const int off = (dt ^ swv) * 32; \
+                          const att_s4 va = __builtin_amdgcn_ds_read_tr16_b64_v4i16((LAS att_s4*)(vp + off)), vb = __builtin_amdgcn_ds_read_tr16_b64_v4i16((LAS att_s4*)(vp + 4096 + off)); \
+                          const att_s8 vf = __builtin_shufflevector(va, vb, 0, 1, 2, 3, 4, 5, 6, 7); \
+                          o[dt] = __builtin_amdgcn_mfma_f32_16x16x32_bf16(vf, pf.v, o[dt], 0, 0, 0); } } \
+                } \
+            } } while (0)
+#define ATT_STEP(t, sfree, snext) do { { const int tq_ = (t) + 3 < ntiles ? (t) + 3 : ntiles - 1; ATT_LOAD(tq_, sfree); } if ((t) < ntiles) ATT_COMPUTE(t); ATT_WRITE(((t) + 1) & 1, snext); __syncthreads(); } while (0)
+        { ATT_LOAD(0, stgA); const int t1_ = 1 < ntiles ? 1 : ntiles - 1, t2_ = 2 < ntiles ? 2 : ntiles - 1; ATT_LOAD(t1_, stgB); ATT_LOAD(t2_, stgC); }
+        ATT_WRITE(0, stgA);
         __syncthreads();
-        for (int t = 0; t < ntiles; ++t) {
-            if (t + 1 < ntiles) ATT_LOAD(t + 1);
-            const bool tl = t < nlat; const int kr = kr_lo + t;
-            const bool active = !tl || (kr >= r0w && kr <= r0w + 7);
-            if (active) {
-                LAS unsigned char* kb = lds + (t & 1) * 32768;
-                const int nst = tl ? 1 : 2;
-                for (int st = 0; st < nst; ++st) {
-                    const int koff = tl ? bs : 32 * st;
-                    f32x4 s0 = (f32x4){0.f, 0.f, 0.f, 0.f}, s1 = (f32x4){0.f, 0.f, 0.f, 0.f};
-                    { const int key = koff + i16, sw = key & 15; LAS unsigned char* kp = kb + key * 256;
-#pragma unroll
-                      for (int sp = 0; sp < 4; ++sp) { const int off = ((4 * sp + g) ^ sw) * 16;
-                          const att_s8 k0 = *(LAS att_s8*)(kp + off), k1 = *(LAS att_s8*)(kp + 4096 + off);
-                          s0 = __builtin_amdgcn_mfma_f32_16x16x32_bf16(k0, qf[sp], s0, 0, 0, 0); s1 = __builtin_amdgcn_mfma_f32_16x16x32_bf16(k1, qf[sp], s1, 0, 0, 0); } }
-                    float tv[8]; float tmax = -1e30f;
-                    if (tl) { LAS float* tr = tab + (kr - r_w + 7) * 31;
-#pragma unroll
-                        for (int e = 0; e < 8; ++e) { const int x = (e >> 2) * 16 + (e & 3); const bool valid = (unsigned)(rel + x) < 16u; int dc = dcb + x; dc = dc < 0 ? 0 : (dc > 30 ? 30 : dc);
-                            const float sv = (e < 4 ? s0[e & 3] : s1[e & 3]) * C1 + tr[dc]; tv[e] = valid ? sv : -1e30f; tmax = fmaxf(tmax, tv[e]); } }
-                    else {
-#pragma unroll
-                        for (int e = 0; e < 8; ++e) { tv[e] = (e < 4 ? s0[e & 3] : s1[e & 3]) * C1; tmax = fmaxf(tmax, tv[e]); } }
-                    tmax = fmaxf(tmax, __shfl_xor(tmax, 16)); tmax = fmaxf(tmax, __shfl_xor(tmax, 32));
-                    const float mn = fmaxf(m, tmax);
-                    if (!__all(mn == m)) { const float al = __builtin_amdgcn_exp2f(m - mn); lsum *= al;
-#pragma unroll
-                        for (int dt = 0; dt < 8; ++dt) o[dt] = o[dt] * al; }
-                    m = mn;
-                    float p[8];
-#pragma unroll
-                    for (int e = 0; e < 8; ++e) { p[e] = tv[e] > -1e29f ? __builtin_amdgcn_exp2f(tv[e] - m) : 0.f; lsum += p[e]; }
-                    union { att_s8 v; unsigned w[4]; } pf;
-                    pf.w[0] = pg8::cvt_pk_bf16(p[0], p[1]); pf.w[1] = pg8::cvt_pk_bf16(p[2], p[3]); pf.w[2] = pg8::cvt_pk_bf16(p[4], p[5]); pf.w[3] = pg8::cvt_pk_bf16(p[6], p[7]);
-                    { const int swv = 4 * (g & 1) + (i16 >> 2); LAS unsigned char* vp = kb + 16384 + (koff + 4 * g + (i16 >> 2)) * 256 + (i16 & 3) * 8;
-#pragma unroll
-                      for (int dt = 0; dt < 8; ++dt) { const int off = (dt ^ swv) * 32;
-                          const att_s4 va = __builtin_amdgcn_ds_read_tr16_b64_v4i16((LAS att_s4*)(vp + off)), vb = __builtin_amdgcn_ds_read_tr16_b64_v4i16((LAS att_s4*)(vp + 4096 + off));
-                          const att_s8 vf = __builtin_shufflevector(va, vb, 0, 1, 2, 3, 4, 5, 6, 7);
-                          o[dt] = __builtin_amdgcn_mfma_f32_16x16x32_bf16(vf, pf.v, o[dt], 0, 0, 0); } }
-                }
-            }
-            if (t + 1 < ntiles) ATT_WRITE((t + 1) & 1);
-            __syncthreads();
-        }
+        for (int t = 0; t < ntiles; t += 3) {
+            ATT_STEP(t, stgA, stgB);
+            ATT_STEP(t + 1, stgB, stgC);
+            ATT_STEP(t + 2, stgC, stgA);
+        }
+#undef ATT_STEP
+#undef ATT_COMPUTE
 #undef ATT_ROW0
 #undef ATT_LOAD
 #undef ATT_WRITE
@@ -732,7 +746,7 @@
 #endif
 #define NREP(id) ((PROBE_ID) == (id) ? 2 : 1)
     float* const XDUM = (float*)(ws + WS_DUMX); bf16* const HDUM = (bf16*)(ws + WS_DUMH);
-    if (IN(0)) { for (int rep = 0; rep < NREP(1); ++rep) { p_ada_partial(F, args); __syncthreads(); p_convert_weights(F, args); p_copy_x(F, args); } SEAM(0); }
+    if (IN(0)) { for (int rep = 0; rep < NREP(1); ++rep) { p_ada_partial(F, args); __syncthreads(); p_convert_weights(F, args); } SEAM(0); }
     if (IN(1)) { p_ada_reduce(F, args); SEAM(1); }
     if (IN(2)) { p_modulate(F, args, MR, ADA, 0, D); SEAM(2); }
 
@@ -760,7 +774,7 @@
         if (IN(pb + 2)) {
             for (int rep = 0; rep < NREP(5); ++rep) {
             const int mrows = use_na ? ML : rows;
-            pg8::Gemm g; pg8::EpiRes E{X, rep == NREP(5) - 1 ? X : XDUM, D, ada_l + 2 * D, ADAW, nullptr, DN_ALPHA};
+            pg8::Gemm g; pg8::EpiRes E{l == 0 ? args.x : X, rep == NREP(5) - 1 ? X : XDUM, D, ada_l + 2 * D, ADAW, nullptr, DN_ALPHA};
             if (use_na) g = pg8::Gemm{(const bf16*)(ws + WS_O), (const bf16*)(ws + WS_WO) + (size_t)j * D * D, mrows, D, D, D, D, 0, 0};
             else { g = pg8::Gemm{(const bf16*)(ws + WS_O), (const bf16*)(ws + WS_WPOOL) + (size_t)j * D * 512, mrows, D, 512, D, 512, 2, 512}; E.colscale = args.pool_scale + (size_t)j * D; }
             pg8::StaticOrder S; S.init(mrows, D, pg8::opaque_s(F.G), pg8::opaque_s((int)blockIdx.x));
@@ -772,7 +786,7 @@
             SEAM(pb + 2);
         }
         if (IN(pb + 3)) { for (int rep = 0; rep < NREP(6); ++rep) { const bool fin = rep == NREP(6) - 1;
-            p_layernorm(F, args, rows, args.ln_mix_g + (size_t)l * D, args.ln_mix_b + (size_t)l * D, fin ? X : XDUM, fin ? H : HDUM, ada_l, 3 * D, 4 * D, ctx_split_mix ? PARTC : nullptr, gate_ctx + 2 * D); } SEAM(pb + 3); }
+            p_layernorm(F, args, rows, args.ln_mix_g + (size_t)l * D, args.ln_mix_b + (size_t)l * D, fin ? X : XDUM, fin ? H : HDUM, ada_l, 3 * D, 4 * D, ctx_split_mix ? PARTC : nullptr, gate_ctx + 2 * D, l == 0 ? args.ctx : nullptr); } SEAM(pb + 3); }
         if (IN(pb + 4)) {
             for (int rep = 0; rep < NREP(7); ++rep) {
             pg8::Gemm g{H, (const bf16*)(ws + WS_WIN) + (size_t)l * 2 * DFF * D, rows, 2 * DFF, D, D, D, 0, 0}; pg8::StaticOrder S; S.init(rows, 2 * DFF, pg8::opaque_s(F.G), pg8::opaque_s((int)blockIdx.x));
@@ -782,7 +796,7 @@
         }
         if (IN(pb + 5)) {
             for (int rep = 0; rep < NREP(8); ++rep) {
-            pg8::Gemm g{(const bf16*)(ws + WS_ACT), (const bf16*)(ws + WS_WOUT) + (size_t)l * D * DFF, ML, D, DFF, DFF, DFF, 0, 0}; pg8::StaticOrder S; S.init(ML, D, pg8::opaque_s(F.G), pg8::opaque_s((int)blockIdx.x));
+            pg8::Gemm g{(const bf16*)(ws + WS_ACT), (const bf16*)(ws + WS_WOUT) + (size_t)l * D * DFF, ML, D, DFF, DFF, DFF, 0, 0}; pg8::StaticOrder S; S.init(ML, D, pg8::opaque_s(F.G), pg8::opaque_s((int)blockIdx.x)); S.rowmajor = 1;
             pg8::EpiRes E{X, rep == NREP(8) - 1 ? X : XDUM, D, ada_l + 5 * D, ADAW, nullptr, DN_ALPHA};
             pg8::gemm_phase<pg8::EpiRes, pg8::StaticOrder, true, true>(F.lds + RING_OFF, g, S, E);
             if (ctx_split_ffn) {
@@ -796,7 +810,7 @@
             const int nrows = l < 2 ? MR : ML;
             for (int rep = 0; rep < NREP(6); ++rep) { const bool fin = rep == NREP(6) - 1;
             p_layernorm(F, args, nrows, args.ln_ffn_g + (size_t)l * D, args.ln_ffn_b + (size_t)l * D, fin ? (last ? args.out : X) : XDUM, fin ? H : HDUM, last ? nullptr : ada_l + (size_t)NCOND * ADAW, 0, D,
-                        ctx_split_ffn ? PARTC : nullptr, gate_ctx + 5 * D); }
+                        ctx_split_ffn ? PARTC : nullptr, gate_ctx + 5 * D, nullptr); }
             if (!last) SEAM(pb + 6);
         }
     }
```

After: 6.617 ms. Within noise of the previous version (-0.6%).
